# Kernel tuning notes

Measured on AMD Instinct MI355X. Metric: run time of the kernel, lower is better.

Reference implementation:

```python
"""Hybrid diffusion / flow-matching backbone: DEPTH layers over a joint [context prefix ; latent tokens] stream.
Each layer: adaLN-modulated RMSNorm, one combined input projection feeding three parallel bidirectional
token mixers (RWKV-7 time mixing, chunked GLA, chunked Gated DeltaNet), each branch projected to D_MODEL and
merged by per-channel sigmoid gates, one output projection, gated residual; then adaLN RMSNorm + squared-ReLU
MLP, gated residual. Context tokens share all weights, are modulated by c_ctx, read only context; every
recurrent latent scan starts from the final context state of the same direction.
Inputs: x (BATCH, SEQ, D_MODEL), c (BATCH, D_MODEL), ctx (BATCH, CTX_LEN, D_MODEL), c_ctx (D_MODEL,),
per-layer weights stacked on a leading DEPTH axis. Output: (BATCH, SEQ, D_MODEL) latent stream.
"""
import math
import jax, jax.numpy as jnp
from jax import lax
import numpy as np

D_MODEL = 1024
BATCH = 1
SEQ = 16384
DEPTH = 4

GRID_W = 64
CTX_LEN = 256
CHUNK = 64
N_BRANCH = 3
BRANCH_W = D_MODEL // 2
NORM_EPS = 1e-6
RW_HEAD = 64
RW_HEADS = BRANCH_W // RW_HEAD
RW_DECAY_LORA = 64
RW_A_LORA = 64
RW_G_LORA = 128
RW_GN_EPS = 64e-5
GLA_HEADS = 4
GLA_DK = 64
GLA_DV = BRANCH_W // GLA_HEADS
GLA_GATE_LORA = 16
GLA_GATE_NORM = 16.0
GDN_HEADS = 4
GDN_HEAD = BRANCH_W // GDN_HEADS
GDN_CONV = 5
MLP_HIDDEN = 4 * D_MODEL
RW_COLS = 3 * BRANCH_W + 2 * RW_DECAY_LORA + 2 * RW_A_LORA + RW_G_LORA
GLA_COLS = 2 * GLA_HEADS * GLA_DK + 2 * BRANCH_W + 2 * GLA_GATE_LORA
GDN_COLS = 4 * BRANCH_W + 4 * GDN_HEADS
GATE_COLS = N_BRANCH * D_MODEL
IN_COLS = RW_COLS + GLA_COLS + GDN_COLS + GATE_COLS


def _split(t, sizes):
    return jnp.split(t, np.cumsum(sizes)[:-1].tolist(), axis=-1)


def rmsnorm(t, g):
    tf = t.astype(jnp.float32)
    tf = tf * lax.rsqrt(jnp.mean(tf * tf, axis=-1, keepdims=True) + NORM_EPS)
    return (tf * g.astype(jnp.float32)).astype(t.dtype)


def l2norm(t):
    tf = t.astype(jnp.float32)
    return tf * lax.rsqrt(jnp.sum(tf * tf, axis=-1, keepdims=True) + 1e-12)


def seg_flip(t, n_ctx):
    return jnp.concatenate([jnp.flip(t[:, :n_ctx], 1), jnp.flip(t[:, n_ctx:], 1)], axis=1)


def dir_stack(t_fwd, t_bwd, n_ctx):
    return jnp.stack([t_fwd, seg_flip(t_bwd, n_ctx)], axis=0)


def dir_pair(t, n_ctx):
    return dir_stack(t[:, :, 0], t[:, :, 1], n_ctx)


def dir_merge(o, n_ctx):
    return o[0] + seg_flip(o[1], n_ctx)


def _centred_dwconv(t, w):
    k = w.shape[0]
    pad = k // 2
    n = t.shape[1]
    tp = jnp.pad(t, ((0, 0), (pad, pad), (0, 0)))
    out = tp[:, 0:n] * w[0]
    for i in range(1, k):
        out = out + tp[:, i:i + n] * w[i]
    return out


def seg_dwconv(t, w, n_ctx):
    return jnp.concatenate([_centred_dwconv(t[:, :n_ctx], w), _centred_dwconv(t[:, n_ctx:], w)], axis=1)


def to_colmajor(t, n_ctx, rows):
    lat = t[:, n_ctx:]
    b, n = lat.shape[:2]
    tail = lat.shape[2:]
    lat = lat.reshape((b, rows, GRID_W) + tail).swapaxes(1, 2).reshape((b, n) + tail)
    return jnp.concatenate([t[:, :n_ctx], lat], axis=1)


def from_colmajor(t, n_ctx, rows):
    lat = t[:, n_ctx:]
    b, n = lat.shape[:2]
    tail = lat.shape[2:]
    lat = lat.reshape((b, GRID_W, rows) + tail).swapaxes(1, 2).reshape((b, n) + tail)
    return jnp.concatenate([t[:, :n_ctx], lat], axis=1)


def seg_modulate(t, n_ctx, shift_c, scale_c, shift_l, scale_l):
    tc = t[:, :n_ctx] * (1 + scale_c) + shift_c
    tl = t[:, n_ctx:] * (1 + scale_l[:, None]) + shift_l[:, None]
    return jnp.concatenate([tc, tl], axis=1)


def seg_gate(t, n_ctx, gate_c, gate_l):
    return jnp.concatenate([t[:, :n_ctx] * gate_c, t[:, n_ctx:] * gate_l[:, None]], axis=1)


def rwkv7_scan(r, w, k, v, kk, b):
    '''RWKV-7 generalized delta rule, inputs (2, B, L, H, N) float32, scanned along L.
    S_t = S_{t-1} (diag(w_t) - kk_t^T b_t) + v_t k_t^T ; y_t = S_t r_t  (S: value x key).'''
    def step(s, inp):
        r_t, w_t, k_t, v_t, kk_t, b_t = inp
        sa = jnp.einsum('zbhvk,zbhk->zbhv', s, kk_t)
        s = s * w_t[..., None, :] - sa[..., :, None] * b_t[..., None, :] + v_t[..., :, None] * k_t[..., None, :]
        return s, jnp.einsum('zbhvk,zbhk->zbhv', s, r_t)
    nd, bsz, _, h, n = r.shape
    s0 = jnp.zeros((nd, bsz, h, n, n), jnp.float32)
    xs = tuple(jnp.moveaxis(t, 2, 0) for t in (r, w, k, v, kk, b))
    _, y = lax.scan(step, s0, xs)
    return jnp.moveaxis(y, 0, 2)


def gla_chunked(q, k, v, log_a):
    '''GLA: S_t = diag(a_t) S_{t-1} + k_t v_t^T, o_t = q_t S_t. q,k,log_a (2,B,L,H,K); v (2,B,L,H,V).'''
    nd, bsz, L, h, dk = q.shape
    dv = v.shape[-1]
    n = L // CHUNK
    cs = lambda t: t.reshape(nd, bsz, n, CHUNK, h, t.shape[-1])
    q, k, v, log_a = cs(q), cs(k), cs(v), cs(log_a)
    bcum = jnp.cumsum(log_a, axis=3)
    b_end = bcum[:, :, :, -1:]
    q_dec = q * jnp.exp(bcum)
    k_inv = k * jnp.exp(-bcum)
    k_end = k * jnp.exp(b_end - bcum)
    causal = jnp.tril(jnp.ones((CHUNK, CHUNK), jnp.float32))
    att = jnp.einsum('zbnthk,zbnshk->zbnhts', q_dec, k_inv) * causal
    o_intra = jnp.einsum('zbnhts,zbnshv->zbnthv', att, v)
    decay_end = jnp.exp(b_end[:, :, :, 0])

    def step(s, inp):
        q_c, k_c, v_c, dec = inp
        o = jnp.einsum('zbthk,zbhkv->zbthv', q_c, s)
        s = s * dec[..., None] + jnp.einsum('zbshk,zbshv->zbhkv', k_c, v_c)
        return s, o
    s0 = jnp.zeros((nd, bsz, h, dk, dv), jnp.float32)
    xs = tuple(jnp.moveaxis(t, 2, 0) for t in (q_dec, k_end, v, decay_end))
    _, o_inter = lax.scan(step, s0, xs)
    return (o_intra + jnp.moveaxis(o_inter, 0, 2)).reshape(nd, bsz, L, h, dv)


def gated_delta_chunked(q, k, v, g, beta):
    '''Gated delta rule: S_t = exp(g_t)(I - b_t k_t k_t^T) S_{t-1} + b_t k_t v_t^T, o_t = q_t S_t.
    q,k (2,B,L,H,K), v (2,B,L,H,V), g,beta (2,B,L,H). Chunked WY form.'''
    nd, bsz, L, h, dk = q.shape
    dv = v.shape[-1]
    n = L // CHUNK
    heads_first = lambda t: jnp.moveaxis(t.reshape(nd, bsz, n, CHUNK, h, -1), 4, 3)
    q, k, v = heads_first(q), heads_first(k), heads_first(v)
    g = jnp.moveaxis(g.reshape(nd, bsz, n, CHUNK, h), 4, 3)
    beta = jnp.moveaxis(beta.reshape(nd, bsz, n, CHUNK, h), 4, 3)
    gam = jnp.cumsum(g, axis=-1)
    incl = jnp.tril(jnp.ones((CHUNK, CHUNK), bool))
    strict = jnp.tril(jnp.ones((CHUNK, CHUNK), bool), -1)
    diff = gam[..., :, None] - gam[..., None, :]
    decay = jnp.where(incl, jnp.exp(jnp.where(incl, diff, 0.0)), 0.0)
    kk = jnp.einsum('zbnhtk,zbnhsk->zbnhts', k, k)
    a_mat = jnp.eye(CHUNK, dtype=jnp.float32) + jnp.where(strict, beta[..., :, None] * kk * decay, 0.0)
    u = lax.linalg.triangular_solve(a_mat, beta[..., None] * v, left_side=True, lower=True, unit_diagonal=True)
    wk = lax.linalg.triangular_solve(a_mat, (beta * jnp.exp(gam))[..., None] * k, left_side=True, lower=True, unit_diagonal=True)
    qk = jnp.einsum('zbnhtk,zbnhsk->zbnhts', q, k) * decay
    q_dec = q * jnp.exp(gam)[..., None]
    k_end = k * jnp.exp(gam[..., -1:] - gam)[..., None]
    dec_end = jnp.exp(gam[..., -1])

    def step(s, inp):
        u_c, wk_c, qk_c, qd_c, ke_c, de_c = inp
        w_c = u_c - jnp.einsum('zbhsk,zbhkv->zbhsv', wk_c, s)
        o = jnp.einsum('zbhtk,zbhkv->zbhtv', qd_c, s) + jnp.einsum('zbhts,zbhsv->zbhtv', qk_c, w_c)
        s = s * de_c[..., None, None] + jnp.einsum('zbhsk,zbhsv->zbhkv', ke_c, w_c)
        return s, o
    s0 = jnp.zeros((nd, bsz, h, dk, dv), jnp.float32)
    xs = tuple(jnp.moveaxis(t, 2, 0) for t in (u, wk, qk, q_dec, k_end, dec_end))
    _, o = lax.scan(step, s0, xs)
    o = jnp.moveaxis(o, 0, 2)
    return jnp.moveaxis(o, 3, 4).reshape(nd, bsz, L, h, dv)


def rwkv7_branch(p, n_ctx, w0, w2, a0, a2, g2, k_k, k_a, r_k, ln_w, ln_b):
    bsz, L, _ = p.shape
    H, N = RW_HEADS, RW_HEAD
    f32 = jnp.float32
    r, k, v, wl, al, gl = _split(p, [BRANCH_W] * 3 + [2 * RW_DECAY_LORA, 2 * RW_A_LORA, RW_G_LORA])
    wl = wl.reshape(bsz, L, 2, RW_DECAY_LORA)
    al = al.reshape(bsz, L, 2, RW_A_LORA)
    w = -jax.nn.softplus(-(w0 + jnp.einsum('blze,zec->blzc', jnp.tanh(wl), w2))) - 0.5
    decay = jnp.exp(-jnp.exp(w.astype(f32)))
    a = jax.nn.sigmoid(a0 + jnp.einsum('blze,zec->blzc', al, a2)).astype(f32)
    g = jax.nn.sigmoid(gl) @ g2
    kk = l2norm((k * k_k).reshape(bsz, L, H, N))
    k_dir = (k[:, :, None] * (1 + (a - 1) * k_a)).reshape(bsz, L, 2, H, N)
    b_dir = kk[:, :, None] * a.reshape(bsz, L, 2, H, N)
    r_h = r.reshape(bsz, L, H, N).astype(f32)
    v_h = v.reshape(bsz, L, H, N).astype(f32)
    y = rwkv7_scan(dir_stack(r_h, r_h, n_ctx), dir_pair(decay.reshape(bsz, L, 2, H, N), n_ctx),
                   dir_pair(k_dir, n_ctx), dir_stack(v_h, v_h, n_ctx), dir_stack(kk, kk, n_ctx),
                   dir_pair(b_dir, n_ctx))
    y = dir_merge(y, n_ctx)
    mu = jnp.mean(y, axis=-1, keepdims=True)
    var = jnp.mean(jnp.square(y - mu), axis=-1, keepdims=True)
    y = (y - mu) * lax.rsqrt(var + RW_GN_EPS) * ln_w.reshape(H, N) + ln_b.reshape(H, N)
    bonus = jnp.einsum('blhn,blzhn,hn->blh', r_h, k_dir, r_k)[..., None] * v_h
    y = (y + bonus).reshape(bsz, L, BRANCH_W)
    return (y * g.astype(f32)).astype(p.dtype)


def gla_branch(p, n_ctx, rows, a2, ab, norm_g):
    bsz, L, _ = p.shape
    H, K, V = GLA_HEADS, GLA_DK, GLA_DV
    f32 = jnp.float32
    q, k, v, og, al = _split(p, [H * K, H * K, H * V, H * V, 2 * GLA_GATE_LORA])
    z = jnp.einsum('blze,zek->blzk', al.reshape(bsz, L, 2, GLA_GATE_LORA), a2) + ab
    log_a = (jax.nn.log_sigmoid(z.astype(f32)) / GLA_GATE_NORM).reshape(bsz, L, 2, H, K)
    q = q.reshape(bsz, L, H, K).astype(f32) * K ** -0.5
    k = k.reshape(bsz, L, H, K).astype(f32)
    v = v.reshape(bsz, L, H, V).astype(f32)
    q, k, v, log_a = (to_colmajor(t, n_ctx, rows) for t in (q, k, v, log_a))
    o = gla_chunked(dir_stack(q, q, n_ctx), dir_stack(k, k, n_ctx), dir_stack(v, v, n_ctx), dir_pair(log_a, n_ctx))
    o = from_colmajor(dir_merge(o, n_ctx), n_ctx, rows)
    o = rmsnorm(o, norm_g) * jax.nn.silu(og.reshape(bsz, L, H, V).astype(f32))
    return o.reshape(bsz, L, BRANCH_W).astype(p.dtype)


def gdn_branch(p, n_ctx, conv_w, a_log, dt_bias, norm_g):
    bsz, L, _ = p.shape
    H, K = GDN_HEADS, GDN_HEAD
    f32 = jnp.float32
    qkv, zg, a, b = _split(p, [3 * BRANCH_W, BRANCH_W, 2 * H, 2 * H])
    qkv = jax.nn.silu(seg_dwconv(qkv, conv_w, n_ctx))
    q, k, v = _split(qkv, [BRANCH_W] * 3)
    q = l2norm(q.reshape(bsz, L, H, K)) * K ** -0.5
    k = l2norm(k.reshape(bsz, L, H, K))
    v = v.reshape(bsz, L, H, K).astype(f32)
    g = -jnp.exp(a_log.astype(f32)) * jax.nn.softplus((a.reshape(bsz, L, 2, H) + dt_bias).astype(f32))
    beta = jax.nn.sigmoid(b.reshape(bsz, L, 2, H).astype(f32))
    o = gated_delta_chunked(dir_stack(q, q, n_ctx), dir_stack(k, k, n_ctx), dir_stack(v, v, n_ctx),
                            dir_pair(g, n_ctx), dir_pair(beta, n_ctx))
    o = dir_merge(o, n_ctx)
    o = rmsnorm(o, norm_g) * jax.nn.silu(zg.reshape(bsz, L, H, K).astype(f32))
    return o.reshape(bsz, L, BRANCH_W).astype(p.dtype)


def sq_relu_mlp(t, w1, w2):
    return jnp.square(jax.nn.relu(t @ w1)) @ w2


def setup_inputs(seed: int = 0) -> dict:
    key = jax.random.key(seed)
    keys = list(jax.random.split(key, 40))

    def nrm(shape, scale):
        return jax.random.normal(keys.pop(), shape, jnp.float32) * scale

    def uni(shape, lo, hi):
        return jax.random.uniform(keys.pop(), shape, jnp.float32, lo, hi)

    D, NL = D_MODEL, DEPTH
    dt = jnp.exp(uni((NL, 2, GDN_HEADS), math.log(1e-3), math.log(1e-1)))
    return {
        'x': nrm((BATCH, SEQ, D), 1.0),
        'c': nrm((BATCH, D), 1.0),
        'ctx': nrm((BATCH, CTX_LEN, D), 1.0),
        'c_ctx': nrm((D,), 1.0),
        'w_mod': nrm((NL, D, 6 * D), 0.02),
        'b_mod': nrm((NL, 6 * D), 0.01),
        'norm1_g': 1.0 + nrm((NL, D), 0.02),
        'w_in': nrm((NL, D, IN_COLS), D ** -0.5),
        'rw_mu': uni((NL, 2, RW_COLS), 0.0, 0.5),
        'rw_w0': uni((NL, 2, BRANCH_W), -6.0, -1.0),
        'rw_w2': nrm((NL, 2, RW_DECAY_LORA, BRANCH_W), 0.1),
        'rw_a0': nrm((NL, 2, BRANCH_W), 0.1),
        'rw_a2': nrm((NL, 2, RW_A_LORA, BRANCH_W), RW_A_LORA ** -0.5),
        'rw_g2': nrm((NL, RW_G_LORA, BRANCH_W), RW_G_LORA ** -0.5),
        'rw_kk': 0.85 + nrm((NL, BRANCH_W), 0.02),
        'rw_ka': 1.0 + nrm((NL, BRANCH_W), 0.02),
        'rw_rk': nrm((NL, RW_HEADS, RW_HEAD), 0.1),
        'rw_ln_w': 1.0 + nrm((NL, BRANCH_W), 0.02),
        'rw_ln_b': nrm((NL, BRANCH_W), 0.01),
        'gla_a2': nrm((NL, 2, GLA_GATE_LORA, GLA_HEADS * GLA_DK), GLA_GATE_LORA ** -0.5),
        'gla_ab': uni((NL, 2, GLA_HEADS * GLA_DK), 0.5, 3.0),
        'gla_norm_g': 1.0 + nrm((NL, GLA_DV), 0.02),
        'gdn_conv': nrm((NL, GDN_CONV, 3 * BRANCH_W), GDN_CONV ** -0.5),
        'gdn_a_log': jnp.log(uni((NL, 2, GDN_HEADS), 1.0, 16.0)),
        'gdn_dt_bias': dt + jnp.log(-jnp.expm1(-dt)),
        'gdn_norm_g': 1.0 + nrm((NL, GDN_HEAD), 0.02),
        'w_branch': nrm((NL, N_BRANCH, BRANCH_W, D), BRANCH_W ** -0.5),
        'w_out': nrm((NL, D, D), D ** -0.5),
        'norm2_g': 1.0 + nrm((NL, D), 0.02),
        'w_mlp1': nrm((NL, D, MLP_HIDDEN), D ** -0.5),
        'w_mlp2': nrm((NL, MLP_HIDDEN, D), MLP_HIDDEN ** -0.5),
        'final_g': 1.0 + nrm((D,), 0.02),
    }


def reference(x, c, ctx, c_ctx, w_mod, b_mod, norm1_g, w_in, rw_mu, rw_w0, rw_w2, rw_a0, rw_a2, rw_g2,
              rw_kk, rw_ka, rw_rk, rw_ln_w, rw_ln_b, gla_a2, gla_ab, gla_norm_g, gdn_conv, gdn_a_log,
              gdn_dt_bias, gdn_norm_g, w_branch, w_out, norm2_g, w_mlp1, w_mlp2, final_g):
    bsz, n_lat, dm = x.shape
    rows = n_lat // GRID_W
    n_ctx = ctx.shape[1]
    h = jnp.concatenate([ctx, x], axis=1)
    for l in range(DEPTH):
        m_lat = jnp.split(jax.nn.silu(c) @ w_mod[l] + b_mod[l], 6, axis=-1)
        m_ctx = jnp.split(jax.nn.silu(c_ctx) @ w_mod[l] + b_mod[l], 6, axis=-1)
        hn = seg_modulate(rmsnorm(h, norm1_g[l]), n_ctx, m_ctx[0], m_ctx[1], m_lat[0], m_lat[1])
        p = hn @ w_in[l]
        p_rw, p_gla, p_gdn, p_gate = _split(p, [RW_COLS, GLA_COLS, GDN_COLS, GATE_COLS])
        mu = rw_mu[l]
        p_rw = seg_dwconv(p_rw, jnp.stack([mu[0], 1 - mu[0] - mu[1], mu[1]]), n_ctx)
        y_rw = rwkv7_branch(p_rw, n_ctx, rw_w0[l], rw_w2[l], rw_a0[l], rw_a2[l], rw_g2[l], rw_kk[l],
                            rw_ka[l], rw_rk[l], rw_ln_w[l], rw_ln_b[l])
        y_gla = gla_branch(p_gla, n_ctx, rows, gla_a2[l], gla_ab[l], gla_norm_g[l])
        y_gdn = gdn_branch(p_gdn, n_ctx, gdn_conv[l], gdn_a_log[l], gdn_dt_bias[l], gdn_norm_g[l])
        branches = jnp.stack([y_rw, y_gla, y_gdn], axis=2)
        gates = jax.nn.sigmoid(p_gate).reshape(bsz, -1, N_BRANCH, dm)
        merged = jnp.sum(jnp.einsum('blgc,gcd->blgd', branches, w_branch[l]) * gates, axis=2)
        mix = merged @ w_out[l]
        if l < DEPTH - 1:
            h = h + seg_gate(mix, n_ctx, m_ctx[2], m_lat[2])
            hn = seg_modulate(rmsnorm(h, norm2_g[l]), n_ctx, m_ctx[3], m_ctx[4], m_lat[3], m_lat[4])
            h = h + seg_gate(sq_relu_mlp(hn, w_mlp1[l], w_mlp2[l]), n_ctx, m_ctx[5], m_lat[5])
        else:
            h = h[:, n_ctx:] + mix[:, n_ctx:] * m_lat[2][:, None]
            hn = rmsnorm(h, norm2_g[l]) * (1 + m_lat[4][:, None]) + m_lat[3][:, None]
            h = h + sq_relu_mlp(hn, w_mlp1[l], w_mlp2[l]) * m_lat[5][:, None]
    return rmsnorm(h, final_g)
```

## Files before the change

kernel.hip:

```cpp
#include <hip/hip_runtime.h>
#include <hip/hip_cooperative_groups.h>
#include <cstdio>
#include <cstdint>
namespace cg = cooperative_groups;

#define LAS __attribute__((address_space(3)))
typedef unsigned short bf16_t;
typedef short bf16x8 __attribute__((ext_vector_type(8)));
typedef float f32x4 __attribute__((ext_vector_type(4)));
typedef float f32x2 __attribute__((ext_vector_type(2)));
typedef unsigned u32x4 __attribute__((ext_vector_type(4)));
typedef unsigned u32x2 __attribute__((ext_vector_type(2)));

constexpr int L = 16640, NCTX = 256, NLAT = 16384, DM = 1024, BW = 512, DEPTH = 4;
constexpr int IN_COLS = 8624;
constexpr int NMAIN = 5888;
constexpr int NWIN = 8960;
constexpr int R_LD = 2048, PG_LD = 3840;
constexpr int GLA_Q = 0, GLA_K = 256, GLA_V = 512, GLA_OG = 1024, GLA_AL = 1536;
constexpr int GDN_QKV = 1568, GDN_ZG = 3104, GDN_A = 3616, GDN_B = 3624;
constexpr int YRW_COL = 1568;

constexpr size_t al256(size_t x) { return (x + 255) & ~(size_t)255; }
constexpr size_t OFF_MOD = 0;
constexpr size_t OFF_H = al256(OFF_MOD + (size_t)4 * 2 * 6144 * 4);
constexpr size_t OFF_HN = OFF_H + (size_t)L * 1024 * 4;
constexpr size_t OFF_WIN = OFF_HN + (size_t)L * 1024 * 2;
constexpr size_t OFF_R = OFF_WIN + (size_t)NWIN * 1024 * 2;
constexpr size_t OFF_PG = OFF_R + (size_t)L * R_LD * 2;
constexpr size_t OFF_B = OFF_PG + (size_t)L * PG_LD * 2;
constexpr size_t OFF_RWG = OFF_B + (size_t)L * 4096 * 2;
constexpr size_t OFF_BONUS = OFF_RWG + (size_t)L * 512 * 2;
constexpr size_t OFF_GLAD = OFF_BONUS + (size_t)L * 8 * 4;
constexpr size_t OFF_GDNC = OFF_GLAD + (size_t)L * 512 * 2;
constexpr size_t OFF_GDNGB = OFF_GDNC + (size_t)L * 1536 * 2;
constexpr size_t OFF_XL = OFF_GDNGB + (size_t)L * 16 * 4;
constexpr size_t OFF_WL = OFF_XL + (size_t)L * 512 * 2;
constexpr size_t OFF_BAR = OFF_WL + (size_t)2560 * 512 * 2;
constexpr size_t WS_END = OFF_BAR + 16384;
constexpr size_t OFF_WBR = OFF_R;
constexpr size_t OFF_WOUT = OFF_WBR + (size_t)3 * 1024 * 512 * 2;
constexpr size_t OFF_W1 = OFF_WOUT + (size_t)1024 * 1024 * 2;
constexpr size_t OFF_W2 = OFF_W1 + (size_t)4096 * 1024 * 2;

constexpr int LDS_BYTES = 131072 + 16;

struct P { const float* in[32]; float* out; unsigned char* ws; };
enum { I_X = 0, I_C, I_CTX, I_CCTX, I_WMOD, I_BMOD, I_N1G, I_WIN, I_RWMU, I_RWW0, I_RWW2, I_RWA0, I_RWA2, I_RWG2, I_RWKK, I_RWKA, I_RWRK,
       I_RWLNW, I_RWLNB, I_GLAA2, I_GLAAB, I_GLANG, I_GDNCONV, I_GDNALOG, I_GDNDT, I_GDNNG, I_WBR, I_WOUT, I_N2G, I_W1, I_W2, I_FINALG };

__device__ __forceinline__ float bf2f(bf16_t b) { return __uint_as_float(((unsigned)b) << 16); }
__device__ __forceinline__ unsigned pk2(float lo, float hi) { unsigned r; asm("v_cvt_pk_bf16_f32 %0, %1, %2" : "=v"(r) : "v"(lo), "v"(hi)); return r; }
__device__ __forceinline__ bf16_t f2bf(float f) { return (bf16_t)(pk2(f, 0.f) & 0xffffu); }
__device__ __forceinline__ float sigmoid_(float x) { return 1.f / (1.f + __expf(-x)); }
__device__ __forceinline__ float silu_(float x) { return x / (1.f + __expf(-x)); }
__device__ __forceinline__ float softplus_(float x) { return fmaxf(x, 0.f) + log1pf(__expf(-fabsf(x))); }
template <int CTRL> __device__ __forceinline__ float dpp_(float x) { return __int_as_float(__builtin_amdgcn_update_dpp(0, __float_as_int(x), CTRL, 0xF, 0xF, true)); }
__device__ __forceinline__ float reduce8(float x) { x += dpp_<0xB1>(x); x += dpp_<0x4E>(x); x += dpp_<0x141>(x); return x; }
__device__ __forceinline__ float reduce16(float x) { x = reduce8(x); x += dpp_<0x140>(x); return x; }
__device__ __forceinline__ float wave_sum(float v) {
    v = reduce16(v);
    const float r0 = __int_as_float(__builtin_amdgcn_readlane(__float_as_int(v), 0)), r1 = __int_as_float(__builtin_amdgcn_readlane(__float_as_int(v), 16));
    const float r2 = __int_as_float(__builtin_amdgcn_readlane(__float_as_int(v), 32)), r3 = __int_as_float(__builtin_amdgcn_readlane(__float_as_int(v), 48));
    return (r0 + r1) + (r2 + r3);
}

__device__ __forceinline__ int otid() { int t = threadIdx.x; asm volatile("" : "+v"(t)); return t; }
__device__ __forceinline__ int osgpr(int x) { asm volatile("" : "+s"(x)); return x; }
namespace pg8 {
constexpr int BM = 256, BK = 64, HALF = 128, HTB = HALF * BK * 2, STAGE_BYTES = 8 * HTB, NXCD = 8, WGM = 8;
__host__ __device__ __forceinline__ int lds_byte(int r, int c) { const int st = (r >> 4) * 2 + (c >> 5), rr = r & 15, cc = c & 31, ob = rr * 64 + cc * 2; return st * 1024 + (ob ^ (((ob >> 9) & 1) << 5)); }
__host__ __device__ __forceinline__ void stage_rc(int b, int& R, int& C) { const int st = b / 1024, sb = b % 1024, swz = sb ^ (((sb >> 9) & 1) << 5); R = (st >> 1) * 16 + swz / 64; C = (st & 1) * 32 + (swz % 64) / 2; }
struct Unit { int pm, pn, k0; };
struct Gemm { const bf16_t* A; const bf16_t* Bt; int M, N, K, nt; };
struct StaticOrder {
    int nM, nN, nwg, G, c, pm0;
    __host__ __device__ void init(int M, int N, int G_, int c_, int pm0_ = 0) { nM = M / BM; nN = N / BM; nwg = nM * nN; G = G_; c = c_; pm0 = pm0_; }
    __host__ __device__ bool next(int i, Unit& u) const {
        const long Lx = (long)i * G + c; if (Lx >= nwg) return false;
        int wgid = (int)Lx; { const int q = nwg / NXCD, r = nwg % NXCD, xcd = wgid % NXCD, off = wgid / NXCD; wgid = (xcd < r ? xcd * (q + 1) : r * (q + 1) + (xcd - r) * q) + off; }
        const int nig = WGM * nN, gid = wgid / nig, fm = gid * WGM, gsz = (nM - fm) < WGM ? (nM - fm) : WGM;
        u.pm = pm0 + fm + ((wgid % nig) % gsz); u.pn = (wgid % nig) / gsz; u.k0 = 0; return true;
    }
};
struct SplitOrder {
    int nN, nunits, G, c, nt;
    __host__ __device__ void init(int N, int K, int nt_, int G_, int c_) { nN = N / BM; nt = nt_; nunits = nN * (K / BK / nt_); G = G_; c = c_; }
    __host__ __device__ bool next(int i, Unit& u) const {
        const int idx = i * G + c; if (idx >= nunits) return false;
        u.pm = 0; u.pn = idx % nN; u.k0 = (idx / nN) * nt; return true;
    }
};
template <class Epi, class Ord>
__device__ __forceinline__ void gemm_phase(LAS unsigned char* lds, const Gemm g, const Ord& S, const Epi& E) {
#ifdef NO_GEMM
    return;
#endif
    const int tid = otid(), wid = __builtin_amdgcn_readfirstlane(tid >> 6), lane = tid & 63, wr = wid >> 2, wc = wid & 3, fr = lane & 15, fq = lane >> 4;
    const int K = g.K, nt = g.nt;
    unsigned voffA[2];
#pragma unroll
    for (int i = 0; i < 2; ++i) { int R, C; stage_rc(tid * 16 + i * 8192, R, C); voffA[i] = (unsigned)(R * K + C) * 2u; }
    const size_t kstep = (size_t)(BK * 2);
    const size_t hstep = (size_t)HALF * K * 2;
    const size_t tstep = 2 * hstep;
    const unsigned ldsw = (unsigned)wid * 1024u;
    const int aoff = lds_byte(wr * 64 + fr, fq * 8), boff = lds_byte(wc * 32 + fr, fq * 8);
#define PG8_SA(b, h) (((b) * 2 + (h)) * HTB)
#define PG8_SB(b, h) ((4 + (b) * 2 + (h)) * HTB)
#define PG8_STAGE(bufoff, gbase, voff) do { _Pragma("unroll") for (int _i = 0; _i < 2; ++_i) \
        __builtin_amdgcn_global_load_lds((const unsigned*)((const char*)(gbase) + (voff)[_i]), (LAS unsigned*)(lds + (bufoff) + ldsw + _i * 8192), 16, 0, 0); } while (0)
#define PG8_LDA(dst, b, h) do { _Pragma("unroll") for (int m = 0; m < 4; ++m) _Pragma("unroll") for (int k = 0; k < 2; ++k) dst[m][k] = *(const LAS bf16x8*)(lds + PG8_SA(b, h) + aoff + m * 2048 + k * 1024); } while (0)
#define PG8_LDB(dst, b, h) do { _Pragma("unroll") for (int n = 0; n < 2; ++n) _Pragma("unroll") for (int k = 0; k < 2; ++k) dst[n][k] = *(const LAS bf16x8*)(lds + PG8_SB(b, h) + boff + n * 2048 + k * 1024); } while (0)
#define PG8_MMA(ai, bj, At, Bt) do { __builtin_amdgcn_s_setprio(1); _Pragma("unroll") for (int m = 0; m < 4; ++m) _Pragma("unroll") for (int n = 0; n < 2; ++n) _Pragma("unroll") for (int k = 0; k < 2; ++k) \
        acc[ai][bj][m][n] = __builtin_amdgcn_mfma_f32_16x16x32_bf16(Bt[n][k], At[m][k], acc[ai][bj][m][n], 0, 0, 0); __builtin_amdgcn_s_setprio(0); } while (0)
#define PG8_WAIT_V(n) asm volatile("s_waitcnt vmcnt(" #n ")" ::: "memory")
#define PG8_WAIT_L(n) asm volatile("s_waitcnt lgkmcnt(" #n ")" ::: "memory")
#define PG8_BAR __builtin_amdgcn_s_barrier()
#define PG8_SCHED __builtin_amdgcn_sched_barrier(0)
    Unit cur, nxt; int ui = 0;
    if (!S.next(0, cur)) return;
    f32x4 acc[2][2][4][2];
#pragma unroll
    for (int a = 0; a < 2; ++a)
#pragma unroll
        for (int b = 0; b < 2; ++b)
#pragma unroll
            for (int m = 0; m < 4; ++m)
#pragma unroll
                for (int n = 0; n < 2; ++n) acc[a][b][m][n] = (f32x4){0.f, 0.f, 0.f, 0.f};
    bf16x8 At[4][2], B0[2][2], B1[2][2];
    const size_t kstep0 = (size_t)(BK * 2);
    const char* cA = (const char*)g.A + (size_t)cur.pm * tstep + (size_t)cur.k0 * kstep0; const char* cB = (const char*)g.Bt + (size_t)cur.pn * tstep + (size_t)cur.k0 * kstep0;
    PG8_STAGE(PG8_SB(0, 0), cB, voffA); PG8_STAGE(PG8_SA(0, 0), cA, voffA); PG8_STAGE(PG8_SB(0, 1), cB + hstep, voffA); PG8_STAGE(PG8_SA(0, 1), cA + hstep, voffA);
    if (wr == 1) PG8_BAR;
    PG8_WAIT_V(4); PG8_BAR;
    PG8_STAGE(PG8_SB(1, 0), cB + kstep, voffA); PG8_STAGE(PG8_SA(1, 0), cA + kstep, voffA); PG8_STAGE(PG8_SB(1, 1), cB + hstep + kstep, voffA);
    PG8_WAIT_V(6); PG8_BAR;
    for (;;) {
        const bool has_next = S.next(ui + 1, nxt);
        const char* nA = has_next ? (const char*)g.A + (size_t)nxt.pm * tstep + (size_t)nxt.k0 * kstep0 : cA; const char* nB = has_next ? (const char*)g.Bt + (size_t)nxt.pn * tstep + (size_t)nxt.k0 * kstep0 : cB;
        for (int t = 0; t < nt; t += 2) {
            const bool last = (t == nt - 2);
            const char* a1 = cA + (size_t)(t + 1) * kstep;
            const char* a2 = last ? nA : cA + (size_t)(t + 2) * kstep; const char* b2 = last ? nB : cB + (size_t)(t + 2) * kstep;
            const char* a3 = a2 + kstep; const char* b3 = b2 + kstep;
            PG8_LDB(B0, 0, 0); PG8_SCHED; PG8_LDA(At, 0, 0); PG8_STAGE(PG8_SA(1, 1), a1 + hstep, voffA);
            PG8_WAIT_L(8); PG8_BAR; PG8_WAIT_L(0); PG8_MMA(0, 0, At, B0); PG8_BAR; PG8_SCHED;
            PG8_LDB(B1, 0, 1); PG8_STAGE(PG8_SB(0, 0), b2, voffA);
            PG8_BAR; PG8_WAIT_L(0); PG8_MMA(0, 1, At, B1); PG8_BAR;
            PG8_LDA(At, 0, 1); PG8_STAGE(PG8_SA(0, 0), a2, voffA);
            PG8_BAR; PG8_WAIT_L(0); PG8_MMA(1, 0, At, B0); PG8_BAR; PG8_SCHED;
            PG8_STAGE(PG8_SB(0, 1), b2 + hstep, voffA);
            PG8_WAIT_V(6); PG8_BAR; PG8_MMA(1, 1, At, B1); PG8_BAR;
            PG8_LDB(B0, 1, 0); PG8_SCHED; PG8_LDA(At, 1, 0); PG8_STAGE(PG8_SA(0, 1), a2 + hstep, voffA);
            PG8_WAIT_L(8); PG8_BAR; PG8_WAIT_L(0); PG8_MMA(0, 0, At, B0); PG8_BAR; PG8_SCHED;
            PG8_LDB(B1, 1, 1); PG8_STAGE(PG8_SB(1, 0), b3, voffA);
            PG8_BAR; PG8_WAIT_L(0); PG8_MMA(0, 1, At, B1); PG8_BAR;
            PG8_LDA(At, 1, 1); PG8_STAGE(PG8_SA(1, 0), a3, voffA);
            PG8_BAR; PG8_WAIT_L(0); PG8_MMA(1, 0, At, B0); PG8_BAR; PG8_SCHED;
            PG8_STAGE(PG8_SB(1, 1), b3 + hstep, voffA);
            PG8_WAIT_V(6); PG8_BAR; PG8_MMA(1, 1, At, B1); PG8_BAR;
        }
        E(acc, cur, wr, wc, fr, fq);
        if (!has_next) break;
#pragma unroll
        for (int a = 0; a < 2; ++a)
#pragma unroll
            for (int b = 0; b < 2; ++b)
#pragma unroll
                for (int m = 0; m < 4; ++m)
#pragma unroll
                    for (int n = 0; n < 2; ++n) acc[a][b][m][n] = (f32x4){0.f, 0.f, 0.f, 0.f};
        cur = nxt; cA = nA; cB = nB; ++ui;
    }
    PG8_WAIT_V(0);
    if (wr == 0) PG8_BAR;
    PG8_BAR;
#undef PG8_SA
#undef PG8_SB
#undef PG8_STAGE
#undef PG8_LDA
#undef PG8_LDB
#undef PG8_MMA
#undef PG8_WAIT_V
#undef PG8_WAIT_L
#undef PG8_BAR
#undef PG8_SCHED
}
}
using pg8::Unit;

#define EPI_LOOP_ROWS for (int ai = 0; ai < 2; ++ai) for (int m = 0; m < 4; ++m)
#define EPI_LOOP_COLS for (int bj = 0; bj < 2; ++bj) for (int n = 0; n < 2; ++n)
struct EpiInMain {
    bf16_t* R; bf16_t* PG;
    __device__ __forceinline__ void operator()(const f32x4 (&acc)[2][2][4][2], const Unit& u, int wr, int wc, int fr, int fq) const {
        bf16_t* dst; int ld, c0;
        if (u.pn < 8) { dst = R; ld = R_LD; c0 = u.pn * 256; } else { dst = PG; ld = PG_LD; c0 = (u.pn - 8) * 256; }
        const int row0 = u.pm * 256 + wr * 64 + fr, col0 = c0 + wc * 32 + 4 * fq;
#pragma unroll
        EPI_LOOP_ROWS { bf16_t* rowp = dst + (size_t)(row0 + ai * 128 + m * 16) * ld + col0;
#pragma unroll
            EPI_LOOP_COLS { const f32x4 v = acc[ai][bj][m][n]; *(u32x2*)(rowp + bj * 128 + n * 16) = (u32x2){pk2(v[0], v[1]), pk2(v[2], v[3])}; } }
    }
};
struct EpiGates {
    bf16_t* G;
    __device__ __forceinline__ void operator()(const f32x4 (&acc)[2][2][4][2], const Unit& u, int wr, int wc, int fr, int fq) const {
        const int row0 = u.pm * 256 + wr * 64 + fr, col0 = u.pn * 256 + wc * 32 + 4 * fq;
#pragma unroll
        EPI_LOOP_ROWS { bf16_t* rowp = G + (size_t)(row0 + ai * 128 + m * 16) * 3072 + col0;
#pragma unroll
            EPI_LOOP_COLS { const f32x4 v = acc[ai][bj][m][n];
                *(u32x2*)(rowp + bj * 128 + n * 16) = (u32x2){pk2(sigmoid_(v[0]), sigmoid_(v[1])), pk2(sigmoid_(v[2]), sigmoid_(v[3]))}; } }
    }
};
template <int GI> struct EpiBranch {
    const bf16_t* G; float* MG; bf16_t* MB;
    __device__ __forceinline__ void operator()(const f32x4 (&acc)[2][2][4][2], const Unit& u, int wr, int wc, int fr, int fq) const {
        const int row0 = u.pm * 256 + wr * 64 + fr, col0 = u.pn * 256 + wc * 32 + 4 * fq;
#pragma unroll
        EPI_LOOP_ROWS { const size_t row = (size_t)(row0 + ai * 128 + m * 16);
#pragma unroll
            EPI_LOOP_COLS { const int col = col0 + bj * 128 + n * 16; const f32x4 v = acc[ai][bj][m][n];
                const u32x2 gq = *(const u32x2*)(G + row * 3072 + GI * 1024 + col);
                f32x4 gv = (f32x4){__uint_as_float(gq[0] << 16), __uint_as_float(gq[0] & 0xffff0000u), __uint_as_float(gq[1] << 16), __uint_as_float(gq[1] & 0xffff0000u)};
                f32x4 r = v * gv;
                if (GI > 0) r += *(const f32x4*)(MG + row * 1024 + col);
                if (GI < 2) *(f32x4*)(MG + row * 1024 + col) = r;
                else *(u32x2*)(MB + row * 1024 + col) = (u32x2){pk2(r[0], r[1]), pk2(r[2], r[3])}; } }
    }
};
struct EpiResid {
    float* H; const float* gate_lat; const float* gate_ctx;
    __device__ __forceinline__ void operator()(const f32x4 (&acc)[2][2][4][2], const Unit& u, int wr, int wc, int fr, int fq) const {
        const int row0 = u.pm * 256 + wr * 64 + fr, col0 = u.pn * 256 + wc * 32 + 4 * fq;
        const float* gp = (u.pm == 0) ? gate_ctx : gate_lat;
        f32x4 gv[2][2];
#pragma unroll
        EPI_LOOP_COLS gv[bj][n] = *(const f32x4*)(gp + col0 + bj * 128 + n * 16);
#pragma unroll
        EPI_LOOP_ROWS { float* rowp = H + (size_t)(row0 + ai * 128 + m * 16) * 1024 + col0;
#pragma unroll
            EPI_LOOP_COLS { f32x4* q = (f32x4*)(rowp + bj * 128 + n * 16); *q = *q + acc[ai][bj][m][n] * gv[bj][n]; } }
    }
};
struct EpiLora {
    bf16_t* B; bf16_t* RWG; const float* w0; const float* a0;
    __device__ __forceinline__ void operator()(const f32x4 (&acc)[2][2][4][2], const Unit& u, int wr, int wc, int fr, int fq) const {
        const int row0 = u.pm * 256 + wr * 64 + fr, blk = u.pn >> 1, cbase = (u.pn & 1) * 256 + wc * 32 + 4 * fq;
        f32x4 bv[2][2];
#pragma unroll
        EPI_LOOP_COLS { const int cc = cbase + bj * 128 + n * 16;
            bv[bj][n] = blk < 2 ? *(const f32x4*)(w0 + blk * 512 + cc) : (blk < 4 ? *(const f32x4*)(a0 + (blk - 2) * 512 + cc) : (f32x4){0.f, 0.f, 0.f, 0.f}); }
        bf16_t* dst; int ld;
        if (blk < 2) { dst = B + 3072 + blk * 512; ld = 4096; } else if (blk < 4) { dst = B + 2048 + (blk - 2) * 512; ld = 4096; } else { dst = RWG; ld = 512; }
#pragma unroll
        EPI_LOOP_ROWS { bf16_t* rowp = dst + (size_t)(row0 + ai * 128 + m * 16) * ld + cbase;
#pragma unroll
            EPI_LOOP_COLS { f32x4 v = acc[ai][bj][m][n] + bv[bj][n];
                if (blk < 2) {
#pragma unroll
                    for (int j = 0; j < 4; ++j) { const float x = -v[j]; const float sp = fmaxf(x, 0.f) + __logf(1.f + __expf(-fabsf(x))); v[j] = 1.f - __expf(-__expf(-sp - 0.5f)); }
                } else if (blk < 4) {
#pragma unroll
                    for (int j = 0; j < 4; ++j) v[j] = sigmoid_(v[j]);
                }
                *(u32x2*)(rowp + bj * 128 + n * 16) = (u32x2){pk2(v[0], v[1]), pk2(v[2], v[3])}; } }
    }
};
struct EpiResidAtomic {
    float* H; const float* gate_ctx;
    __device__ __forceinline__ void operator()(const f32x4 (&acc)[2][2][4][2], const Unit& u, int wr, int wc, int fr, int fq) const {
        const int row0 = u.pm * 256 + wr * 64 + fr, col0 = u.pn * 256 + wc * 32 + 4 * fq;
        const float* gp = gate_ctx + col0;
#pragma unroll
        EPI_LOOP_ROWS { float* rowp = H + (size_t)(row0 + ai * 128 + m * 16) * 1024 + col0;
#pragma unroll
            EPI_LOOP_COLS { const f32x4 v = acc[ai][bj][m][n] * *(const f32x4*)(gp + bj * 128 + n * 16); float* q = rowp + bj * 128 + n * 16;
                unsafeAtomicAdd(q, v[0]); unsafeAtomicAdd(q + 1, v[1]); unsafeAtomicAdd(q + 2, v[2]); unsafeAtomicAdd(q + 3, v[3]); }
            asm volatile("" ::: "memory"); }
    }
};
struct EpiMlp1 {
    bf16_t* U;
    __device__ __forceinline__ void operator()(const f32x4 (&acc)[2][2][4][2], const Unit& u, int wr, int wc, int fr, int fq) const {
        const int row0 = u.pm * 256 + wr * 64 + fr, col0 = u.pn * 256 + wc * 32 + 4 * fq;
#pragma unroll
        EPI_LOOP_ROWS { bf16_t* rowp = U + (size_t)(row0 + ai * 128 + m * 16) * 4096 + col0;
#pragma unroll
            EPI_LOOP_COLS { f32x4 v = acc[ai][bj][m][n];
#pragma unroll
                for (int j = 0; j < 4; ++j) { const float t = fmaxf(v[j], 0.f); v[j] = t * t; }
                *(u32x2*)(rowp + bj * 128 + n * 16) = (u32x2){pk2(v[0], v[1]), pk2(v[2], v[3])}; } }
    }
};

__device__ __forceinline__ void convert_T(const float* src, int ld, int K, int n0, int ncols, bf16_t* dst, LAS float* tile, int wg, int nwg) {
    const int ntn = (ncols + 63) >> 6, ntk = K >> 6, tid = otid();
    for (int t = wg; t < ntn * ntk; t += nwg) {
        const int tn = t / ntk, tk = t - tn * ntk, k0 = tk * 64, nb = tn * 64;
#pragma unroll
        for (int i = 0; i < 2; ++i) { const int idx = tid + i * 512, kk = idx >> 4, n4 = (idx & 15) * 4;
            f32x4 v = (f32x4){0.f, 0.f, 0.f, 0.f};
            if (nb + n4 < ncols) v = *(const f32x4*)(src + (size_t)(k0 + kk) * ld + n0 + nb + n4);
            tile[kk * 65 + n4 + 0] = v[0]; tile[kk * 65 + n4 + 1] = v[1]; tile[kk * 65 + n4 + 2] = v[2]; tile[kk * 65 + n4 + 3] = v[3]; }
        __syncthreads();
        { const int nn = tid >> 3, k8 = (tid & 7) * 8;
          if (nb + nn < ncols) { const LAS float* s = tile + k8 * 65 + nn;
              u32x4 o; o[0] = pk2(s[0], s[65]); o[1] = pk2(s[130], s[195]); o[2] = pk2(s[260], s[325]); o[3] = pk2(s[390], s[455]);
              *(u32x4*)(dst + (size_t)(nb + nn) * K + k0 + k8) = o; } }
        __syncthreads();
    }
}

__device__ __forceinline__ void phase_mod(const P& p, LAS unsigned char* lds) {
    const float* c = p.in[I_C]; const float* cc = p.in[I_CCTX]; const float* wm = p.in[I_WMOD]; const float* bm = p.in[I_BMOD];
    float* MOD = (float*)(p.ws + OFF_MOD);
    LAS float* red = (LAS float*)lds;
    const int tid = otid();
    for (int blk = blockIdx.x; blk < 256; blk += gridDim.x) {
        const int l = blk >> 6, col0 = (blk & 63) * 96;
        if (tid < 384) {
            const int cgp = tid % 24, ks = tid / 24;
            f32x4 a0 = (f32x4){0.f, 0.f, 0.f, 0.f}, a1 = a0;
            const float* w = wm + (size_t)l * 1024 * 6144 + col0 + cgp * 4;
#pragma unroll 8
            for (int k = ks * 64; k < ks * 64 + 64; ++k) {
                const f32x4 wv = *(const f32x4*)(w + (size_t)k * 6144);
                const float s0 = silu_(c[k]), s1 = silu_(cc[k]);
                a0 += wv * s0; a1 += wv * s1;
            }
            LAS f32x4* r4 = (LAS f32x4*)red;
            r4[(ks * 24 + cgp) * 2 + 0] = a0; r4[(ks * 24 + cgp) * 2 + 1] = a1;
        }
        __syncthreads();
        if (tid < 192) {
            const int col = tid % 96, s = tid / 96;
            float sum = 0.f;
#pragma unroll
            for (int k2 = 0; k2 < 16; ++k2) sum += red[((k2 * 24 + (col >> 2)) * 2 + s) * 4 + (col & 3)];
            MOD[((size_t)l * 2 + s) * 6144 + col0 + col] = sum + bm[l * 6144 + col0 + col];
        }
        __syncthreads();
    }
}

template <bool FROM_INPUT>
__device__ __forceinline__ void phase_norm(const P& p, int l, const float* gamma, int shift_idx, int scale_idx) {
    float* H = (float*)(p.ws + OFF_H); bf16_t* HN = (bf16_t*)(p.ws + OFF_HN);
    const float* MOD = (const float*)(p.ws + OFF_MOD) + (size_t)l * 2 * 6144;
    const int tid_ = otid(); const int wave = tid_ >> 6, lane = tid_ & 63;
    for (int row = blockIdx.x * 8 + wave; row < L; row += gridDim.x * 8) {
        const float* src = FROM_INPUT ? (row < NCTX ? p.in[I_CTX] + (size_t)row * 1024 : p.in[I_X] + (size_t)(row - NCTX) * 1024) : H + (size_t)row * 1024;
        f32x4 v[4]; float ss = 0.f;
#pragma unroll
        for (int j = 0; j < 4; ++j) { v[j] = *(const f32x4*)(src + j * 256 + lane * 4); ss += (v[j][0] * v[j][0] + v[j][1] * v[j][1]) + (v[j][2] * v[j][2] + v[j][3] * v[j][3]); }
        ss = wave_sum(ss);
        const float rstd = rsqrtf(ss * (1.f / 1024.f) + 1e-6f);
        const float* m = MOD + (row < NCTX ? 6144 : 0);
#pragma unroll
        for (int j = 0; j < 4; ++j) { const int col = j * 256 + lane * 4;
            const f32x4 g = *(const f32x4*)(gamma + col), sh = *(const f32x4*)(m + shift_idx * 1024 + col), sc = *(const f32x4*)(m + scale_idx * 1024 + col);
            const f32x4 o = v[j] * rstd * g * (sc + 1.f) + sh;
            *(u32x2*)(HN + (size_t)row * 1024 + col) = (u32x2){pk2(o[0], o[1]), pk2(o[2], o[3])};
            if (FROM_INPUT) *(f32x4*)(H + (size_t)row * 1024 + col) = v[j]; }
    }
}

constexpr int TT = 13;
__device__ __forceinline__ void phase_prep(const P& p, int l, LAS unsigned char* lds) {
    const bf16_t* R = (const bf16_t*)(p.ws + OFF_R); const bf16_t* PG = (const bf16_t*)(p.ws + OFF_PG);
    bf16_t* B = (bf16_t*)(p.ws + OFF_B); bf16_t* XL = (bf16_t*)(p.ws + OFF_XL);
    bf16_t* GLAD = (bf16_t*)(p.ws + OFF_GLAD); bf16_t* GDNC = (bf16_t*)(p.ws + OFF_GDNC); float* GDNGB = (float*)(p.ws + OFF_GDNGB);
    const float* mu = p.in[I_RWMU] + (size_t)l * 2 * 1920;
    const float* kkw = p.in[I_RWKK] + l * 512;
    const float* ga2 = p.in[I_GLAA2] + (size_t)l * 2 * 16 * 256; const float* gab = p.in[I_GLAAB] + l * 512;
    const float* cw = p.in[I_GDNCONV] + (size_t)l * 5 * 1536; const float* alog = p.in[I_GDNALOG] + l * 8; const float* dtb = p.in[I_GDNDT] + l * 8;
    LAS float* gal = (LAS float*)lds;
    LAS float* red = gal + TT * 32;
    const int tid = otid(), wave = tid >> 6;
    const int c = tid;
    const int gz = tid >> 8, gk = tid & 255;
    for (int tile = blockIdx.x; tile < L / TT; tile += gridDim.x) {
        const int t0 = tile * TT;
        if (tid < TT * 32) { const int tt = tid >> 5, e = tid & 31; gal[tt * 32 + e] = bf2f(PG[(size_t)(t0 + tt) * PG_LD + GLA_AL + e]); }
        {
            float xr[TT + 2], xk[TT + 2], xv[TT + 2], xe[TT + 2];
#pragma unroll
            for (int i = 0; i < TT + 2; ++i) { const int rr = t0 - 1 + i;
                if (rr >= 0 && rr < L) { const bf16_t* rp = R + (size_t)rr * R_LD + c; xr[i] = bf2f(rp[0]); xk[i] = bf2f(rp[512]); xv[i] = bf2f(rp[1024]); xe[i] = (c < 384) ? bf2f(rp[1536]) : 0.f; }
                else { xr[i] = 0.f; xk[i] = 0.f; xv[i] = 0.f; xe[i] = 0.f; } }
            const float mr0 = mu[c], mr1 = mu[1920 + c], mk0 = mu[512 + c], mk1 = mu[1920 + 512 + c], mv0 = mu[1024 + c], mv1 = mu[1920 + 1024 + c];
            const float me0 = (c < 384) ? mu[1536 + c] : 0.f, me1 = (c < 384) ? mu[1920 + 1536 + c] : 0.f;
            const float kkc = kkw[c];
#pragma unroll
            for (int tt = 0; tt < TT; ++tt) {
                const int t = t0 + tt;
                const float hp = (t != 0 && t != NCTX) ? 1.f : 0.f, hn = (t != NCTX - 1 && t != L - 1) ? 1.f : 0.f;
                const float r = mr0 * hp * xr[tt] + (1.f - mr0 - mr1) * xr[tt + 1] + mr1 * hn * xr[tt + 2];
                const float k = mk0 * hp * xk[tt] + (1.f - mk0 - mk1) * xk[tt + 1] + mk1 * hn * xk[tt + 2];
                const float v = mv0 * hp * xv[tt] + (1.f - mv0 - mv1) * xv[tt + 1] + mv1 * hn * xv[tt + 2];
                float e = me0 * hp * xe[tt] + (1.f - me0 - me1) * xe[tt + 1] + me1 * hn * xe[tt + 2];
                if (c < 128) e = tanhf(e); else if (c >= 256 && c < 384) e = sigmoid_(e); else if (c >= 384) e = 0.f;
                const float kr = k * kkc;
                const float ssq = wave_sum(kr * kr);
                bf16_t* bp = B + (size_t)t * 4096 + c;
                bp[0] = f2bf(r); bp[512] = f2bf(k); bp[1024] = f2bf(v); bp[1536] = f2bf(kr * rsqrtf(ssq + 1e-12f));
                XL[(size_t)t * 512 + c] = f2bf(e);
            }
        }
        __syncthreads();
        {
        float ga2v[16];
#pragma unroll
        for (int e = 0; e < 16; ++e) ga2v[e] = ga2[(gz * 16 + e) * 256 + gk];
        const float gabv = gab[gz * 256 + gk];
#pragma unroll
        for (int tt = 0; tt < TT; ++tt) {
            float zv = gabv;
#pragma unroll
            for (int e = 0; e < 16; ++e) zv += gal[tt * 32 + gz * 16 + e] * ga2v[e];
            const float la = -softplus_(-zv) * (1.f / 16.f);
            GLAD[(size_t)(t0 + tt) * 512 + tid] = f2bf(-expm1f(la));
        }
        }
        {
            float cwv[5], xv[TT + 4];
#pragma unroll
            for (int i = 0; i < 5; ++i) cwv[i] = cw[i * 1536 + 1024 + c];
#pragma unroll
            for (int i = 0; i < TT + 4; ++i) { const int rr = t0 - 2 + i; xv[i] = (rr >= 0 && rr < L) ? bf2f(PG[(size_t)rr * PG_LD + GDN_QKV + 1024 + c]) : 0.f; }
#pragma unroll
            for (int tt = 0; tt < TT; ++tt) { const int t = t0 + tt; float sv = 0.f;
#pragma unroll
                for (int i = 0; i < 5; ++i) { const int rr = t + i - 2; const bool ok_ = (rr >= 0) && (rr < L) && ((rr < NCTX) == (t < NCTX)); if (ok_) sv += xv[tt + i] * cwv[i]; }
                GDNC[(size_t)t * 1536 + 1024 + c] = f2bf(silu_(sv)); }
        }
        float oq[TT], ok[TT];
        {
            float cwq[5], cwk[5], xq[TT + 4], xk[TT + 4];
#pragma unroll
            for (int i = 0; i < 5; ++i) { cwq[i] = cw[i * 1536 + c]; cwk[i] = cw[i * 1536 + 512 + c]; }
#pragma unroll
            for (int i = 0; i < TT + 4; ++i) { const int rr = t0 - 2 + i;
                if (rr >= 0 && rr < L) { const bf16_t* rp = PG + (size_t)rr * PG_LD + GDN_QKV + c; xq[i] = bf2f(rp[0]); xk[i] = bf2f(rp[512]); } else { xq[i] = 0.f; xk[i] = 0.f; } }
#pragma unroll
            for (int tt = 0; tt < TT; ++tt) {
                const int t = t0 + tt; float sq = 0.f, sk = 0.f;
#pragma unroll
                for (int i = 0; i < 5; ++i) { const int rr = t + i - 2; const bool ok_ = (rr >= 0) && (rr < L) && ((rr < NCTX) == (t < NCTX));
                    if (ok_) { sq += xq[tt + i] * cwq[i]; sk += xk[tt + i] * cwk[i]; } }
                oq[tt] = silu_(sq); ok[tt] = silu_(sk);
                const float pq = wave_sum(oq[tt] * oq[tt]), pk = wave_sum(ok[tt] * ok[tt]);
                if ((tid & 63) == 0) { red[(tt * 8 + wave) * 2 + 0] = pq; red[(tt * 8 + wave) * 2 + 1] = pk; }
            }
        }
        __syncthreads();
#pragma unroll
        for (int tt = 0; tt < TT; ++tt) {
            const int w0i = (wave >> 1) * 2;
            const float ssq = red[(tt * 8 + w0i) * 2 + 0] + red[(tt * 8 + w0i + 1) * 2 + 0], ssk = red[(tt * 8 + w0i) * 2 + 1] + red[(tt * 8 + w0i + 1) * 2 + 1];
            bf16_t* gp = GDNC + (size_t)(t0 + tt) * 1536 + c;
            gp[0] = f2bf(oq[tt] * rsqrtf(ssq + 1e-12f) * 0.08838834764831845f); gp[512] = f2bf(ok[tt] * rsqrtf(ssk + 1e-12f));
        }
        if (tid < TT * 16) { const int tt = tid >> 4, j = tid & 15, t = t0 + tt;
            float o;
            if (j < 8) { const float a = bf2f(PG[(size_t)t * PG_LD + GDN_A + j]); o = __expf(-__expf(alog[j]) * softplus_(a + dtb[j])); }
            else o = sigmoid_(bf2f(PG[(size_t)t * PG_LD + GDN_B + (j - 8)]));
            GDNGB[t * 16 + j] = o; }
        __syncthreads();
    }
}
__device__ __forceinline__ void build_wl(const P& p, int l, int wg, int nwg) {
    const float* w2 = p.in[I_RWW2] + (size_t)l * 2 * 64 * 512; const float* a2 = p.in[I_RWA2] + (size_t)l * 2 * 64 * 512; const float* g2 = p.in[I_RWG2] + (size_t)l * 128 * 512;
    bf16_t* WL = (bf16_t*)(p.ws + OFF_WL);
    const int tid = otid();
    for (int it = wg * 512 + tid; it < 2560 * 64; it += nwg * 512) {
        const int kc = it / 2560, n = it - kc * 2560, k0 = kc * 8, blk = n >> 9, cc = n & 511;
        const float* src = nullptr; int kb = 0, kn = 0;
        if (blk == 0) { src = w2; kb = 0; kn = 64; } else if (blk == 1) { src = w2 + 64 * 512; kb = 64; kn = 64; }
        else if (blk == 2) { src = a2; kb = 128; kn = 64; } else if (blk == 3) { src = a2 + 64 * 512; kb = 192; kn = 64; }
        else { src = g2; kb = 256; kn = 128; }
        float v[8];
#pragma unroll
        for (int j = 0; j < 8; ++j) { const int k = k0 + j - kb; v[j] = (k >= 0 && k < kn) ? src[(size_t)k * 512 + cc] : 0.f; }
        u32x4 o; o[0] = pk2(v[0], v[1]); o[1] = pk2(v[2], v[3]); o[2] = pk2(v[4], v[5]); o[3] = pk2(v[6], v[7]);
        *(u32x4*)(WL + (size_t)n * 512 + k0) = o;
    }
}

constexpr int TB = 32, NBLK = L / TB;
__device__ __forceinline__ int tok_seq(int z, int j) { return z == 0 ? j : (j < NCTX ? NCTX - 1 - j : L - 1 - (j - NCTX)); }
__device__ __forceinline__ int tok_gla(int z, int j) {
    if (j < NCTX) return z == 0 ? j : NCTX - 1 - j;
    const int jj = j - NCTX, pp = z == 0 ? jj : NLAT - 1 - jj;
    return NCTX + (pp & 255) * 64 + (pp >> 8);
}

template <int NCW> struct ScanRole {
    bool cons, prod; int ct;
    __device__ __forceinline__ ScanRole(int tid) {
        const int w = tid >> 6, lane = tid & 63;
        if (NCW == 4) { cons = w < 4; prod = !cons; ct = tid & 255; }
        else { cons = w < 2; prod = (w & 2) != 0; ct = cons ? tid : ((((w >> 2) << 1) | (w & 1)) * 64 + lane); }
    }
};
__device__ __forceinline__ float rowpair_sum(float x) {
    const unsigned u = __float_as_uint(x); auto r = __builtin_amdgcn_permlane16_swap(u, u, false, false);
    return __uint_as_float(r[0]) + __uint_as_float(r[1]);
}
#define SCAN_BARRIER() asm volatile("s_waitcnt lgkmcnt(0)\n\ts_barrier" ::: "memory")
__device__ __forceinline__ float bfraw2f(unsigned short b) { return __uint_as_float(((unsigned)b) << 16); }
__device__ __forceinline__ f32x4 bf4(u32x2 r) { return (f32x4){__uint_as_float(r[0] << 16), __uint_as_float(r[0] & 0xffff0000u), __uint_as_float(r[1] << 16), __uint_as_float(r[1] & 0xffff0000u)}; }

__device__ __forceinline__ void scan_rwkv(const P& p, int l, int unit, LAS unsigned char* lds) {
    const int z = unit >> 5, h = (unit >> 2) & 7, rq = unit & 3;
    const bf16_t* B = (const bf16_t*)(p.ws + OFF_B); bf16_t* Y = (bf16_t*)(p.ws + OFF_PG) + YRW_COL + z * 512 + h * 64 + rq * 16;
    const float* kaw = p.in[I_RWKA] + l * 512 + h * 64;
    LAS float* vec = (LAS float*)lds;
    LAS float* vv = vec + 2 * TB * 320;
    LAS float* yo = vv + 2 * TB * 16;
    const int tid = otid(); const ScanRole<4> role(tid); const int ct = role.ct; const bool prod = role.prod, cons = role.cons;
    u32x2 pr[2], pk[2], pkk[2], pa[2], pw[2]; unsigned short pv[2];
    const f32x4 kac4 = *(const f32x4*)(kaw + (ct & 15) * 4);
    auto p_load = [&](int blk) {
#pragma unroll
        for (int i = 0; i < 2; ++i) { const int idx = ct + i * 256, s = idx >> 4, n4 = idx & 15; const int t = tok_seq(z, blk * TB + s);
            const bf16_t* bp = B + (size_t)t * 4096 + h * 64 + n4 * 4;
            pr[i] = *(const u32x2*)(bp); pk[i] = *(const u32x2*)(bp + 512); pkk[i] = *(const u32x2*)(bp + 1536); pa[i] = *(const u32x2*)(bp + 2048 + z * 512); pw[i] = *(const u32x2*)(bp + 3072 + z * 512); }
#pragma unroll
        for (int i = 0; i < 2; ++i) { const int idx = ct + i * 256, s = idx >> 4, r = idx & 15; const int t = tok_seq(z, blk * TB + s); pv[i] = B[(size_t)t * 4096 + 1024 + h * 64 + rq * 16 + r]; }
    };
    auto p_write = [&](int buf) {
#pragma unroll
        for (int i = 0; i < 2; ++i) { const int idx = ct + i * 256, s = idx >> 4, n4 = idx & 15;
            LAS float* d = vec + ((buf * TB + s) * 16 + n4) * 20;
            const f32x4 kk = bf4(pkk[i]), a = bf4(pa[i]);
            *(LAS f32x4*)(d) = kk; *(LAS f32x4*)(d + 4) = 1.f - bf4(pw[i]); *(LAS f32x4*)(d + 8) = kk * a;
            *(LAS f32x4*)(d + 12) = bf4(pk[i]) * ((a - 1.f) * kac4 + 1.f); *(LAS f32x4*)(d + 16) = bf4(pr[i]); }
#pragma unroll
        for (int i = 0; i < 2; ++i) vv[buf * TB * 16 + ct + i * 256] = bfraw2f(pv[i]);
    };
    auto p_yout = [&](int blk) {
        const int buf = blk & 1;
#pragma unroll
        for (int i = 0; i < 2; ++i) { const int idx = ct + i * 256, s = idx >> 4, r = idx & 15; const int t = tok_seq(z, blk * TB + s);
            const f32x4 y0 = *(const LAS f32x4*)(yo + (buf * TB * 16 + idx) * 8), y1 = *(const LAS f32x4*)(yo + (buf * TB * 16 + idx) * 8 + 4);
            Y[(size_t)t * PG_LD + r] = f2bf(((y0[0] + y0[1]) + (y0[2] + y0[3])) + ((y1[0] + y1[1]) + (y1[2] + y1[3]))); }
    };
    const int irow = (ct >> 4) & 15, ks = ct & 15;
    f32x2 S0 = (f32x2){0.f, 0.f}, S1 = S0;
    struct Vx { f32x4 kk, w, b, k, r; float v; };
    auto c_ld = [&](Vx& x, int buf, int s) {
        const LAS float* d = vec + ((buf * TB + s) * 16 + ks) * 20;
        x.kk = *(const LAS f32x4*)(d); x.w = *(const LAS f32x4*)(d + 4); x.b = *(const LAS f32x4*)(d + 8); x.k = *(const LAS f32x4*)(d + 12);
        x.r = *(const LAS f32x4*)(d + 16); x.v = vv[(buf * TB + s) * 16 + irow];
    };
    float sa = 0.f;
    auto c_step = [&](const Vx& x, const f32x4& kkn, int buf, int s) {
        const f32x2 vv2 = (f32x2){x.v, x.v}, nsa = (f32x2){-sa, -sa};
        S0 = S0 * (f32x2){x.w[0], x.w[1]} + (vv2 * (f32x2){x.k[0], x.k[1]} + nsa * (f32x2){x.b[0], x.b[1]});
        S1 = S1 * (f32x2){x.w[2], x.w[3]} + (vv2 * (f32x2){x.k[2], x.k[3]} + nsa * (f32x2){x.b[2], x.b[3]});
        const f32x2 y2 = S0 * (f32x2){x.r[0], x.r[1]} + S1 * (f32x2){x.r[2], x.r[3]};
        const f32x2 s2 = S0 * (f32x2){kkn[0], kkn[1]} + S1 * (f32x2){kkn[2], kkn[3]};
        float yp = y2[0] + y2[1], sp = s2[0] + s2[1];
        yp += dpp_<0xB1>(yp); sp += dpp_<0xB1>(sp); sp += dpp_<0x4E>(sp);
        sp += dpp_<0x141>(sp); sp += dpp_<0x140>(sp);
        sa = sp;
        yo[((buf * TB + s) * 16 + irow) * 8 + (ks >> 1)] = yp;
    };
    if (prod) { p_load(0); p_write(0); p_load(1); }
    SCAN_BARRIER();
    for (int b = 0; b < NBLK; ++b) {
        if (prod) {
            if (b + 1 < NBLK) p_write((b + 1) & 1);
            if (b + 2 < NBLK) p_load(b + 2);
            if (b > 0) p_yout(b - 1);
        } else if (cons) {
            const int buf = b & 1;
            Vx xa, xb;
            c_ld(xa, buf, 0);
            { const f32x2 s2 = S0 * (f32x2){xa.kk[0], xa.kk[1]} + S1 * (f32x2){xa.kk[2], xa.kk[3]}; sa = reduce16(s2[0] + s2[1]); }
#pragma unroll
            for (int s = 0; s < TB; s += 2) {
                c_ld(xb, buf, s + 1); c_step(xa, xb.kk, buf, s);
                c_ld(xa, buf, s + 2);
                c_step(xb, xa.kk, buf, s + 1);
            }
        }
        SCAN_BARRIER();
    }
    if (prod) p_yout(NBLK - 1);
    SCAN_BARRIER();
}

__device__ __forceinline__ void scan_gla(const P& p, int l, int unit, LAS unsigned char* lds) {
    const int z = unit >> 4, h = (unit >> 2) & 3, cb = unit & 3;
    const bf16_t* PG = (const bf16_t*)(p.ws + OFF_PG); const bf16_t* GLAD = (const bf16_t*)(p.ws + OFF_GLAD);
    bf16_t* O = (bf16_t*)(p.ws + OFF_R) + z * 512 + h * 128 + cb * 32;
    LAS float* vec = (LAS float*)lds;
    LAS float* vv = vec + 2 * TB * 192;
    LAS float* yo = vv + 2 * TB * 32;
    const int tid = otid(); const ScanRole<4> role(tid); const int ct = role.ct; const bool prod = role.prod, cons = role.cons;
    unsigned short pq[8], pk[8], pa[8], pv[4];
    auto p_load = [&](int blk) {
#pragma unroll
        for (int i = 0; i < 8; ++i) { const int idx = ct + i * 256, s = idx >> 6, n = idx & 63; const int t = tok_gla(z, blk * TB + s);
            const bf16_t* bp = PG + (size_t)t * PG_LD + h * 64 + n;
            pq[i] = bp[GLA_Q]; pk[i] = bp[GLA_K]; pa[i] = GLAD[(size_t)t * 512 + z * 256 + h * 64 + n]; }
#pragma unroll
        for (int i = 0; i < 4; ++i) { const int idx = ct + i * 256, s = idx >> 5, r = idx & 31; const int t = tok_gla(z, blk * TB + s);
            pv[i] = PG[(size_t)t * PG_LD + GLA_V + h * 128 + cb * 32 + r]; }
    };
    auto p_write = [&](int buf) {
#pragma unroll
        for (int i = 0; i < 8; ++i) { const int idx = ct + i * 256, s = idx >> 6, n = idx & 63;
            LAS float* d = vec + ((buf * TB + s) * 8 + (n >> 3)) * 24 + (n & 7);
            d[0] = bfraw2f(pq[i]) * 0.125f; d[8] = bfraw2f(pk[i]); d[16] = 1.f - bfraw2f(pa[i]); }
#pragma unroll
        for (int i = 0; i < 4; ++i) vv[buf * TB * 32 + ct + i * 256] = bfraw2f(pv[i]);
    };
    auto p_yout = [&](int blk) {
        const int buf = blk & 1;
#pragma unroll
        for (int i = 0; i < 4; ++i) { const int idx = ct + i * 256, s = idx >> 5, r = idx & 31; const int t = tok_gla(z, blk * TB + s);
            const f32x4 y0 = *(const LAS f32x4*)(yo + (buf * TB * 32 + idx) * 4);
            O[(size_t)t * R_LD + r] = f2bf((y0[0] + y0[1]) + (y0[2] + y0[3])); }
    };
    const int icol = (ct >> 3) & 31, ks = ct & 7;
    f32x2 S[4];
#pragma unroll
    for (int j = 0; j < 4; ++j) S[j] = (f32x2){0.f, 0.f};
    struct Vx { f32x4 q0, q1, k0, k1, a0, a1; float v; };
    auto c_ld = [&](Vx& x, int buf, int s) {
        const LAS float* d = vec + ((buf * TB + s) * 8 + ks) * 24;
        x.q0 = *(const LAS f32x4*)(d); x.q1 = *(const LAS f32x4*)(d + 4); x.k0 = *(const LAS f32x4*)(d + 8); x.k1 = *(const LAS f32x4*)(d + 12);
        x.a0 = *(const LAS f32x4*)(d + 16); x.a1 = *(const LAS f32x4*)(d + 20); x.v = vv[(buf * TB + s) * 32 + icol];
    };
    auto c_upd = [&](const Vx& x) -> float {
        const f32x2 vv2 = (f32x2){x.v, x.v};
        S[0] = S[0] * (f32x2){x.a0[0], x.a0[1]} + vv2 * (f32x2){x.k0[0], x.k0[1]};
        S[1] = S[1] * (f32x2){x.a0[2], x.a0[3]} + vv2 * (f32x2){x.k0[2], x.k0[3]};
        S[2] = S[2] * (f32x2){x.a1[0], x.a1[1]} + vv2 * (f32x2){x.k1[0], x.k1[1]};
        S[3] = S[3] * (f32x2){x.a1[2], x.a1[3]} + vv2 * (f32x2){x.k1[2], x.k1[3]};
        const f32x2 y2 = (S[0] * (f32x2){x.q0[0], x.q0[1]} + S[1] * (f32x2){x.q0[2], x.q0[3]}) + (S[2] * (f32x2){x.q1[0], x.q1[1]} + S[3] * (f32x2){x.q1[2], x.q1[3]});
        return y2[0] + y2[1];
    };
    if (prod) { p_load(0); p_write(0); p_load(1); }
    SCAN_BARRIER();
    for (int b = 0; b < NBLK; ++b) {
        if (prod) {
            if (b + 1 < NBLK) p_write((b + 1) & 1);
            if (b + 2 < NBLK) p_load(b + 2);
            if (b > 0) p_yout(b - 1);
        } else if (cons) {
            const int buf = b & 1;
            Vx xa, xb;
            c_ld(xa, buf, 0);
#pragma unroll
            for (int s = 0; s < TB; s += 2) {
                c_ld(xb, buf, s + 1);
                float ya = c_upd(xa);
                c_ld(xa, buf, s + 2);
                float yb = c_upd(xb);
                ya += dpp_<0xB1>(ya); yb += dpp_<0xB1>(yb);
                yo[((buf * TB + s) * 32 + icol) * 4 + (ks >> 1)] = ya; yo[((buf * TB + s + 1) * 32 + icol) * 4 + (ks >> 1)] = yb;
            }
        }
        SCAN_BARRIER();
    }
    if (prod) p_yout(NBLK - 1);
    SCAN_BARRIER();
}

__device__ __forceinline__ void scan_gdn(const P& p, int l, int unit, LAS unsigned char* lds) {
    const int z = unit >> 6, h = (unit >> 4) & 3, cb = unit & 15;
    const bf16_t* GDNC = (const bf16_t*)(p.ws + OFF_GDNC); const float* GDNGB = (const float*)(p.ws + OFF_GDNGB);
    bf16_t* O = (bf16_t*)(p.ws + OFF_R) + 1024 + z * 512 + h * 128 + cb * 8;
    LAS float* vec = (LAS float*)lds;
    LAS float* vv = vec + 2 * TB * 384;
    LAS float* sc = vv + 2 * TB * 8;
    LAS float* yo = sc + 2 * TB * 2;
    const int tid = otid(); const ScanRole<4> role(tid); const int ct = role.ct; const bool prod = role.prod, cons = role.cons;
    u32x2 pq[4], pk[4]; unsigned short pv; float psc = 0.f;
    auto p_load = [&](int blk) {
#pragma unroll
        for (int i = 0; i < 4; ++i) { const int idx = ct + i * 256, s = idx >> 5, n4 = idx & 31; const int t = tok_seq(z, blk * TB + s);
            const bf16_t* bp = GDNC + (size_t)t * 1536 + h * 128 + n4 * 4;
            pq[i] = *(const u32x2*)(bp); pk[i] = *(const u32x2*)(bp + 512); }
        { const int s = ct >> 3, r = ct & 7; const int t = tok_seq(z, blk * TB + s); pv = GDNC[(size_t)t * 1536 + 1024 + h * 128 + cb * 8 + r]; }
        if (ct < 64) { const int s = ct >> 1, w = ct & 1; const int t = tok_seq(z, blk * TB + s); psc = GDNGB[t * 16 + w * 8 + z * 4 + h]; }
    };
    auto p_write = [&](int buf) {
#pragma unroll
        for (int i = 0; i < 4; ++i) { const int idx = ct + i * 256, s = idx >> 5, n4 = idx & 31;
            LAS float* d = vec + ((buf * TB + s) * 32 + n4) * 12;
            *(LAS f32x4*)(d) = bf4(pq[i]); *(LAS f32x4*)(d + 4) = bf4(pk[i]); }
        vv[buf * TB * 8 + ct] = bfraw2f(pv);
        if (ct < 64) sc[buf * TB * 2 + ct] = psc;
    };
    auto p_yout = [&](int blk) {
        const int buf = blk & 1; const int s = ct >> 3, r = ct & 7; const int t = tok_seq(z, blk * TB + s);
        const f32x4 y0 = *(const LAS f32x4*)(yo + (buf * TB * 8 + ct) * 8), y1 = *(const LAS f32x4*)(yo + (buf * TB * 8 + ct) * 8 + 4);
        O[(size_t)t * R_LD + r] = f2bf(((y0[0] + y0[1]) + (y0[2] + y0[3])) + ((y1[0] + y1[1]) + (y1[2] + y1[3])));
    };
    const int icol = (ct >> 5) & 7, ks = ct & 31;
    f32x2 S0 = (f32x2){0.f, 0.f}, S1 = S0;
    struct Vx { f32x4 q, k; float v; f32x2 gb; };
    auto c_ld = [&](Vx& x, int buf, int s) {
        const LAS float* d = vec + ((buf * TB + s) * 32 + ks) * 12;
        x.q = *(const LAS f32x4*)(d); x.k = *(const LAS f32x4*)(d + 4);
        x.v = vv[(buf * TB + s) * 8 + icol]; x.gb = *(const LAS f32x2*)(sc + (buf * TB + s) * 2);
    };
    float dd = 0.f;
    auto c_step = [&](const Vx& x, const f32x4& kn, int buf, int s) {
        const float eg = x.gb[0];
        const float cc = x.gb[1] * (x.v - eg * dd);
        const f32x2 eg2 = (f32x2){eg, eg}, cc2 = (f32x2){cc, cc};
        S0 = S0 * eg2 + cc2 * (f32x2){x.k[0], x.k[1]};
        S1 = S1 * eg2 + cc2 * (f32x2){x.k[2], x.k[3]};
        const f32x2 y2 = S0 * (f32x2){x.q[0], x.q[1]} + S1 * (f32x2){x.q[2], x.q[3]};
        const f32x2 d2 = S0 * (f32x2){kn[0], kn[1]} + S1 * (f32x2){kn[2], kn[3]};
        float yp = y2[0] + y2[1], dp = d2[0] + d2[1];
        yp += dpp_<0xB1>(yp); dp += dpp_<0xB1>(dp); yp += dpp_<0x4E>(yp); dp += dpp_<0x4E>(dp);
        dp += dpp_<0x141>(dp); dp += dpp_<0x140>(dp);
        dp = rowpair_sum(dp);
        dd = dp;
        yo[((buf * TB + s) * 8 + icol) * 8 + (ks >> 2)] = yp;
    };
    if (prod) { p_load(0); p_write(0); p_load(1); }
    SCAN_BARRIER();
    for (int b = 0; b < NBLK; ++b) {
        if (prod) {
            if (b + 1 < NBLK) p_write((b + 1) & 1);
            if (b + 2 < NBLK) p_load(b + 2);
            if (b > 0) p_yout(b - 1);
        } else if (cons) {
            const int buf = b & 1;
            Vx xa, xb;
            c_ld(xa, buf, 0);
            { const f32x2 d2 = S0 * (f32x2){xa.k[0], xa.k[1]} + S1 * (f32x2){xa.k[2], xa.k[3]}; dd = rowpair_sum(reduce16(d2[0] + d2[1])); }
#pragma unroll
            for (int s = 0; s < TB; s += 2) {
                c_ld(xb, buf, s + 1); c_step(xa, xb.k, buf, s);
                c_ld(xa, buf, s + 2);
                c_step(xb, xa.k, buf, s + 1);
            }
        }
        SCAN_BARRIER();
    }
    if (prod) p_yout(NBLK - 1);
    SCAN_BARRIER();
}

__device__ __forceinline__ void unpack8(const u32x4 r, float (&f)[8]) {
#pragma unroll
    for (int j = 0; j < 4; ++j) { f[2 * j] = __uint_as_float(r[j] << 16); f[2 * j + 1] = __uint_as_float(r[j] & 0xffff0000u); }
}
__device__ __forceinline__ u32x4 pack8(const float (&f)[8]) { u32x4 o; o[0] = pk2(f[0], f[1]); o[1] = pk2(f[2], f[3]); o[2] = pk2(f[4], f[5]); o[3] = pk2(f[6], f[7]); return o; }
__device__ __forceinline__ void phase_post(const P& p, int l, LAS unsigned char* lds) {
    const bf16_t* PG = (const bf16_t*)(p.ws + OFF_PG); const bf16_t* Rb = (const bf16_t*)(p.ws + OFF_R); const bf16_t* B = (const bf16_t*)(p.ws + OFF_B);
    const bf16_t* RWG = (const bf16_t*)(p.ws + OFF_RWG);
    bf16_t* YC = (bf16_t*)(p.ws + OFF_GDNC);
    const int tid = otid(), wave = tid >> 6, lane = tid & 63, c0 = lane * 8;
    float lnw[8], lnb[8], kac[8], rkc[8], gng[8], dng[8];
#pragma unroll
    for (int j = 0; j < 8; ++j) { lnw[j] = p.in[I_RWLNW][l * 512 + c0 + j]; lnb[j] = p.in[I_RWLNB][l * 512 + c0 + j]; kac[j] = p.in[I_RWKA][l * 512 + c0 + j]; rkc[j] = p.in[I_RWRK][l * 512 + c0 + j];
        gng[j] = p.in[I_GLANG][l * 128 + ((c0 + j) & 127)]; dng[j] = p.in[I_GDNNG][l * 128 + ((c0 + j) & 127)]; }
#pragma unroll 1
    for (int t = blockIdx.x * 8 + wave; t < L; t += gridDim.x * 8) {
        const bf16_t* pgr = PG + (size_t)t * PG_LD; const bf16_t* br = B + (size_t)t * 4096 + c0; const bf16_t* rr = Rb + (size_t)t * R_LD + c0;
        const u32x4 qy0 = *(const u32x4*)(pgr + YRW_COL + c0), qy1 = *(const u32x4*)(pgr + YRW_COL + 512 + c0);
        const u32x4 qr = *(const u32x4*)(br), qk = *(const u32x4*)(br + 512), qv = *(const u32x4*)(br + 1024), qa0 = *(const u32x4*)(br + 2048), qa1 = *(const u32x4*)(br + 2560);
        const u32x4 qg = *(const u32x4*)(RWG + (size_t)t * 512 + c0);
        const u32x4 qo0 = *(const u32x4*)(rr), qo1 = *(const u32x4*)(rr + 512), qd0 = *(const u32x4*)(rr + 1024), qd1 = *(const u32x4*)(rr + 1536);
        const u32x4 qog = *(const u32x4*)(pgr + GLA_OG + c0), qzg = *(const u32x4*)(pgr + GDN_ZG + c0);
        float a[8], b[8], o[8];
        unpack8(qy0, a); unpack8(qy1, b);
        float s = 0.f;
#pragma unroll
        for (int j = 0; j < 8; ++j) { a[j] += b[j]; s += a[j]; }
        const float mean = reduce8(s) * (1.f / 64.f);
        float s2 = 0.f;
#pragma unroll
        for (int j = 0; j < 8; ++j) { a[j] -= mean; s2 += a[j] * a[j]; }
        const float rstd = rsqrtf(reduce8(s2) * (1.f / 64.f) + 64e-5f);
        {
            float r[8], k[8], z0[8], z1[8];
            unpack8(qr, r); unpack8(qk, k); unpack8(qa0, z0); unpack8(qa1, z1);
            float sb = 0.f;
#pragma unroll
            for (int j = 0; j < 8; ++j) sb += r[j] * rkc[j] * (k[j] * (1.f + (z0[j] - 1.f) * kac[j]) + k[j] * (1.f + (z1[j] - 1.f) * kac[j]));
            const float bon = reduce8(sb);
            unpack8(qv, r); unpack8(qg, k);
#pragma unroll
            for (int j = 0; j < 8; ++j) o[j] = (a[j] * rstd * lnw[j] + lnb[j] + bon * r[j]) * k[j];
            *(u32x4*)(YC + (size_t)t * 512 + c0) = pack8(o);
        }
        unpack8(qo0, a); unpack8(qo1, b);
        s = 0.f;
#pragma unroll
        for (int j = 0; j < 8; ++j) { a[j] += b[j]; s += a[j] * a[j]; }
        float rs = rsqrtf(reduce16(s) * (1.f / 128.f) + 1e-6f);
        unpack8(qog, b);
#pragma unroll
        for (int j = 0; j < 8; ++j) o[j] = a[j] * rs * gng[j] * silu_(b[j]);
        *(u32x4*)(YC + (size_t)L * 512 + (size_t)t * 512 + c0) = pack8(o);
        unpack8(qd0, a); unpack8(qd1, b);
        s = 0.f;
#pragma unroll
        for (int j = 0; j < 8; ++j) { a[j] += b[j]; s += a[j] * a[j]; }
        rs = rsqrtf(reduce16(s) * (1.f / 128.f) + 1e-6f);
        unpack8(qzg, b);
#pragma unroll
        for (int j = 0; j < 8; ++j) o[j] = a[j] * rs * dng[j] * silu_(b[j]);
        *(u32x4*)(YC + (size_t)2 * L * 512 + (size_t)t * 512 + c0) = pack8(o);
    }
}

__device__ __forceinline__ void phase_final(const P& p) {
    const float* H = (const float*)(p.ws + OFF_H); const float* gamma = p.in[I_FINALG];
    const int tid_ = otid(); const int wave = tid_ >> 6, lane = tid_ & 63;
    for (int row = blockIdx.x * 8 + wave; row < NLAT; row += gridDim.x * 8) {
        const float* src = H + (size_t)(row + NCTX) * 1024;
        f32x4 v[4]; float ss = 0.f;
#pragma unroll
        for (int j = 0; j < 4; ++j) { v[j] = *(const f32x4*)(src + j * 256 + lane * 4); ss += (v[j][0] * v[j][0] + v[j][1] * v[j][1]) + (v[j][2] * v[j][2] + v[j][3] * v[j][3]); }
        ss = wave_sum(ss);
        const float rstd = rsqrtf(ss * (1.f / 1024.f) + 1e-6f);
#pragma unroll
        for (int j = 0; j < 4; ++j) { const int col = j * 256 + lane * 4; const f32x4 g = *(const f32x4*)(gamma + col);
            *(f32x4*)(p.out + (size_t)row * 1024 + col) = v[j] * rstd * g; }
    }
}


#define XB_TMO      128
#define XB_XCNT(j)  (256  + 64 * (j))
#define XB_XSUB(j)  (1280 + 64 * (j))
#define XB_XGEN(j)  (2304 + 64 * (j))
#define XB_TOP      3328
#define XB_TOPGEN   3392
#define XCD_BAR_WORDS 3456
#define XB_SPIN_CAP (1u << 18)
__device__ __forceinline__ unsigned xb_ld(unsigned* p)              { return __hip_atomic_load(p, __ATOMIC_RELAXED, __HIP_MEMORY_SCOPE_AGENT); }
__device__ __forceinline__ unsigned xb_add(unsigned* p, unsigned v) { return __hip_atomic_fetch_add(p, v, __ATOMIC_RELAXED, __HIP_MEMORY_SCOPE_AGENT); }
__device__ __forceinline__ unsigned xb_xcc_id() { return (unsigned)__builtin_amdgcn_s_getreg((3 << 11) | 20) & 0xFu; }
#define XB_SPIN(cond, bar) do { unsigned _sp = 0; while (cond) { __builtin_amdgcn_s_sleep(1); \
    if ((++_sp & 255u) == 0u) { if (xb_ld(&(bar)[XB_TMO])) break; if (_sp > XB_SPIN_CAP) { atomicAdd(&(bar)[XB_TMO], 1u); break; } } } } while (0)
struct XcdBarrier { unsigned* bar; unsigned x; volatile LAS unsigned* st; };
__device__ __forceinline__ XcdBarrier xcd_barrier_post(unsigned* bar, volatile LAS unsigned* st) {
    XcdBarrier b; b.bar = bar; b.x = xb_xcc_id(); b.st = st;
    if (threadIdx.x == 0) (void)xb_add(&bar[XB_XCNT(b.x)], 1u);
    return b;
}
__device__ __forceinline__ void xcd_barrier_complete(unsigned* bar, unsigned x, unsigned& nloc, unsigned& nx) {
    const unsigned G = gridDim.x * gridDim.y * gridDim.z;
    unsigned sum, cnt, mine, sp = 0u;
    for (;;) {
        sum = 0u; cnt = 0u; mine = 0u;
#pragma unroll
        for (unsigned j = 0; j < 16; ++j) { const unsigned c = xb_ld(&bar[XB_XCNT(j)]); sum += c; cnt += (c > 0u) ? 1u : 0u; mine = (j == x) ? c : mine; }
        if (sum == G) break;
        __builtin_amdgcn_s_sleep(1);
        if ((++sp & 255u) == 0u) { if (xb_ld(&bar[XB_TMO])) break; if (sp > XB_SPIN_CAP) { atomicAdd(&bar[XB_TMO], 1u); break; } }
    }
    nloc = mine > 0u ? mine : 1u; nx = cnt > 0u ? cnt : 1u;
}
__device__ __forceinline__ void xcd_barrier(const XcdBarrier& b) {
    asm volatile("s_waitcnt vmcnt(0)" ::: "memory");
    __syncthreads();
    if (threadIdx.x == 0) {
        unsigned* bar = b.bar;
        __builtin_amdgcn_s_waitcnt(0);
        unsigned nloc = b.st[0], nx = b.st[1];
        if (nloc == 0u) { xcd_barrier_complete(bar, b.x, nloc, nx); b.st[0] = nloc; b.st[1] = nx; }
        const unsigned old = xb_add(&bar[XB_XSUB(b.x)], 1u);
        const unsigned gen = old / nloc;
        if (old + 1u == (gen + 1u) * nloc) {
            __builtin_amdgcn_fence(__ATOMIC_RELEASE, "agent");
            asm volatile("s_waitcnt vmcnt(0)" ::: "memory");
            const unsigned og = xb_add(&bar[XB_TOP], 1u);
            const unsigned tg = og / nx;
            if (og + 1u == (tg + 1u) * nx) xb_add(&bar[XB_TOPGEN], 1u);
            else XB_SPIN(xb_ld(&bar[XB_TOPGEN]) == tg, bar);
            __builtin_amdgcn_fence(__ATOMIC_ACQUIRE, "agent");
            xb_add(&bar[XB_XGEN(b.x)], 1u);
            asm volatile("s_waitcnt vmcnt(0)" ::: "memory");
        } else {
            XB_SPIN(xb_ld(&bar[XB_XGEN(b.x)]) == gen, bar);
            __builtin_amdgcn_fence(__ATOMIC_ACQUIRE, "agent");
            asm volatile("s_waitcnt vmcnt(0)" ::: "memory");
        }
    }
    __syncthreads();
}

__global__ void __launch_bounds__(512, 2) fwd_megakernel(P p) {
    extern __shared__ __attribute__((aligned(16))) unsigned char shm_raw[];
    LAS unsigned char* lds = (LAS unsigned char*)shm_raw;
    cg::grid_group grid = cg::this_grid();
    const int G = gridDim.x, wg = blockIdx.x;
    unsigned char* ws = p.ws;
    float* H = (float*)(ws + OFF_H); bf16_t* HN = (bf16_t*)(ws + OFF_HN); bf16_t* WIN = (bf16_t*)(ws + OFF_WIN);
    const float* MODall = (const float*)(ws + OFF_MOD);

    volatile LAS unsigned* xbst = (volatile LAS unsigned*)(lds + 131072);
    if (threadIdx.x == 0) { xbst[0] = 0u; xbst[1] = 0u; xbst[2] = 0u; xbst[3] = 0u; }
    __syncthreads();
    const XcdBarrier xb = xcd_barrier_post((unsigned*)(ws + OFF_BAR), xbst);
    phase_mod(p, lds);
    grid.sync();
    for (int l = 0; l < DEPTH; ++l) {
        const float* MOD = MODall + (size_t)l * 2 * 6144;
        const bool lastl = (l == DEPTH - 1);
        const int Mg = lastl ? NLAT : L, pm0 = lastl ? 1 : 0;
        if (l == 0) phase_norm<true>(p, l, p.in[I_N1G] + l * 1024, 0, 1); else phase_norm<false>(p, l, p.in[I_N1G] + l * 1024, 0, 1);
        {
            const float* win = p.in[I_WIN] + (size_t)l * 1024 * IN_COLS;
            convert_T(win, IN_COLS, 1024, 0, 1920, WIN, (LAS float*)lds, wg, G);
            convert_T(win, IN_COLS, 1024, 1920, 3632, WIN + (size_t)2048 * 1024, (LAS float*)lds, (wg + 64) % G, G);
            convert_T(win, IN_COLS, 1024, 5552, 3072, WIN + (size_t)NMAIN * 1024, (LAS float*)lds, (wg + 128) % G, G);
            build_wl(p, l, wg, G);
        }
        xcd_barrier(xb);
        {
            pg8::Gemm g{HN, WIN, L, NMAIN, 1024, 16}; pg8::StaticOrder S; S.init(L, NMAIN, G, wg);
            EpiInMain E{(bf16_t*)(ws + OFF_R), (bf16_t*)(ws + OFF_PG)};
            pg8::gemm_phase(lds, g, S, E);
        }
        xcd_barrier(xb);
#ifndef NO_PREP
        phase_prep(p, l, lds);
        xcd_barrier(xb);
        {
            pg8::Gemm g{(const bf16_t*)(ws + OFF_XL), (const bf16_t*)(ws + OFF_WL), L, 2560, 512, 8}; pg8::StaticOrder S; S.init(L, 2560, G, wg);
            EpiLora E{(bf16_t*)(ws + OFF_B), (bf16_t*)(ws + OFF_RWG), p.in[I_RWW0] + (size_t)l * 1024, p.in[I_RWA0] + (size_t)l * 1024};
            pg8::gemm_phase(lds, g, S, E);
        }
#endif
        xcd_barrier(xb);
#ifndef NO_SCAN
        if (wg < 64) scan_rwkv(p, l, wg, lds);
        else if (wg < 96) scan_gla(p, l, wg - 64, lds);
        else if (wg < 224) scan_gdn(p, l, wg - 96, lds);
#endif
        xcd_barrier(xb);
#ifndef NO_POST
        phase_post(p, l, lds);
#endif
        xcd_barrier(xb);
        {
            convert_T(p.in[I_WBR] + (size_t)l * 3 * 512 * 1024, 1024, 512, 0, 1024, (bf16_t*)(ws + OFF_WBR), (LAS float*)lds, wg, G);
            convert_T(p.in[I_WBR] + (size_t)l * 3 * 512 * 1024 + (size_t)512 * 1024, 1024, 512, 0, 1024, (bf16_t*)(ws + OFF_WBR) + (size_t)1024 * 512, (LAS float*)lds, (wg + 128) % G, G);
            convert_T(p.in[I_WBR] + (size_t)l * 3 * 512 * 1024 + (size_t)2 * 512 * 1024, 1024, 512, 0, 1024, (bf16_t*)(ws + OFF_WBR) + (size_t)2 * 1024 * 512, (LAS float*)lds, wg, G);
            convert_T(p.in[I_WOUT] + (size_t)l * 1024 * 1024, 1024, 1024, 0, 1024, (bf16_t*)(ws + OFF_WOUT), (LAS float*)lds, wg, G);
            convert_T(p.in[I_W1] + (size_t)l * 1024 * 4096, 4096, 1024, 0, 4096, (bf16_t*)(ws + OFF_W1), (LAS float*)lds, wg, G);
            convert_T(p.in[I_W2] + (size_t)l * 4096 * 1024, 1024, 4096, 0, 1024, (bf16_t*)(ws + OFF_W2), (LAS float*)lds, wg, G);
            pg8::Gemm g{HN, WIN + (size_t)NMAIN * 1024, L, 3072, 1024, 16}; pg8::StaticOrder S; S.init(Mg, 3072, G, wg, pm0);
            EpiGates E{(bf16_t*)(ws + OFF_B)};
            pg8::gemm_phase(lds, g, S, E);
        }
        xcd_barrier(xb);
        {
            const bf16_t* YC = (const bf16_t*)(ws + OFF_GDNC); const bf16_t* WBR = (const bf16_t*)(ws + OFF_WBR);
            pg8::StaticOrder S; S.init(Mg, 1024, G, wg, pm0);
            { pg8::Gemm g{YC, WBR, L, 1024, 512, 8}; EpiBranch<0> E{(const bf16_t*)(ws + OFF_B), (float*)(ws + OFF_PG), HN}; pg8::gemm_phase(lds, g, S, E); }
            { pg8::Gemm g{YC + (size_t)L * 512, WBR + (size_t)1024 * 512, L, 1024, 512, 8}; EpiBranch<1> E{(const bf16_t*)(ws + OFF_B), (float*)(ws + OFF_PG), HN}; pg8::gemm_phase(lds, g, S, E); }
            { pg8::Gemm g{YC + (size_t)2 * L * 512, WBR + (size_t)2 * 1024 * 512, L, 1024, 512, 8}; EpiBranch<2> E{(const bf16_t*)(ws + OFF_B), (float*)(ws + OFF_PG), HN}; pg8::gemm_phase(lds, g, S, E); }
        }
        xcd_barrier(xb);
        {
            pg8::Gemm g{HN, (const bf16_t*)(ws + OFF_WOUT), L, 1024, 1024, 16}; pg8::StaticOrder S; S.init(Mg, 1024, G, wg, pm0);
            EpiResid E{H, MOD + 2 * 1024, MOD + 6144 + 2 * 1024};
            pg8::gemm_phase(lds, g, S, E);
        }
        xcd_barrier(xb);
        phase_norm<false>(p, l, p.in[I_N2G] + l * 1024, 3, 4);
        xcd_barrier(xb);
        {
            pg8::Gemm g{HN, (const bf16_t*)(ws + OFF_W1), L, 4096, 1024, 16}; pg8::StaticOrder S; S.init(Mg, 4096, G, wg, pm0);
            EpiMlp1 E{(bf16_t*)(ws + OFF_B)};
            pg8::gemm_phase(lds, g, S, E);
        }
        xcd_barrier(xb);
        {
            pg8::Gemm g{(const bf16_t*)(ws + OFF_B), (const bf16_t*)(ws + OFF_W2), L, 1024, 4096, 64}; pg8::StaticOrder S; S.init(Mg, 1024, G, wg, pm0);
            EpiResid E{H, MOD + 5 * 1024, MOD + 6144 + 5 * 1024};
            pg8::gemm_phase(lds, g, S, E);
        }
        xcd_barrier(xb);
    }
    phase_final(p);
}

extern "C" void kernel_launch(void* const* d_in, const int* in_sizes, int n_in, void* d_out, int out_size, void* d_ws, size_t ws_size, hipStream_t stream) {
    static int grid_blocks = 0;
    if (n_in != 32 || ws_size < WS_END || out_size != NLAT * DM) {
        fprintf(stderr, "kernel_launch: unexpected shapes / workspace (n_in %d, ws %zu need %zu, out %d)\n", n_in, ws_size, (size_t)WS_END, out_size);
        hipMemsetAsync(d_out, 0xFF, (size_t)out_size * 4, stream);
        return;
    }
    if (!grid_blocks) {
        int dev = 0, cus = 0, per_cu = 0;
        hipGetDevice(&dev);
        hipDeviceGetAttribute(&cus, hipDeviceAttributeMultiprocessorCount, dev);
        hipFuncSetAttribute((const void*)fwd_megakernel, hipFuncAttributeMaxDynamicSharedMemorySize, LDS_BYTES);
        hipOccupancyMaxActiveBlocksPerMultiprocessor(&per_cu, (const void*)fwd_megakernel, 512, LDS_BYTES);
        if (per_cu < 1) per_cu = 1;
        grid_blocks = cus * 1;
        (void)hipGetLastError();
    }
    P p{};
    for (int i = 0; i < 32; ++i) p.in[i] = (const float*)d_in[i];
    p.out = (float*)d_out; p.ws = (unsigned char*)d_ws;
    (void)hipMemsetAsync((unsigned char*)d_ws + OFF_BAR, 0, 16384, stream);
    void* args[] = {&p};
    hipError_t e = hipLaunchCooperativeKernel((const void*)fwd_megakernel, dim3(grid_blocks), dim3(512), args, LDS_BYTES, stream);
    if (e != hipSuccess) fprintf(stderr, "cooperative launch failed: %s (grid %d)\n", hipGetErrorString(e), grid_blocks);
}
```

Before: 12.00 ms.

## Permute GEMM B rows for contiguous epilogue stores, cheapen transcendentals, hoist scan LDS bases

Staged B-tile rows are permuted so each lane's MFMA output columns become contiguous groups of 8. Epilogues then write adjacent 4-wide chunks instead of 16-strided ones. The branch-merge epilogue now accumulates in a bf16 buffer rather than an fp32 scratch buffer, which cuts memory traffic but adds rounding at each branch. Several transcendentals (softplus/exp chains, tanh, expm1) are replaced with algebraically equivalent sigmoid/exp forms, and the scan consumers hoist per-block LDS base pointers out of the inner loops.

```diff
diff --git a/kernel.hip b/kernel.hip
--- a/kernel.hip
+++ b/kernel.hip
@@ -70,6 +70,7 @@
 namespace pg8 {
 constexpr int BM = 256, BK = 64, HALF = 128, HTB = HALF * BK * 2, STAGE_BYTES = 8 * HTB, NXCD = 8, WGM = 8;
 __host__ __device__ __forceinline__ int lds_byte(int r, int c) { const int st = (r >> 4) * 2 + (c >> 5), rr = r & 15, cc = c & 31, ob = rr * 64 + cc * 2; return st * 1024 + (ob ^ (((ob >> 9) & 1) << 5)); }
+__host__ __device__ __forceinline__ int perm32(int rho) { const int n = rho >> 4, i = rho & 15; return 8 * (i >> 2) + 4 * n + (i & 3); }
 __host__ __device__ __forceinline__ void stage_rc(int b, int& R, int& C) { const int st = b / 1024, sb = b % 1024, swz = sb ^ (((sb >> 9) & 1) << 5); R = (st >> 1) * 16 + swz / 64; C = (st & 1) * 32 + (swz % 64) / 2; }
 struct Unit { int pm, pn, k0; };
 struct Gemm { const bf16_t* A; const bf16_t* Bt; int M, N, K, nt; };
@@ -98,9 +99,10 @@
 #endif
     const int tid = otid(), wid = __builtin_amdgcn_readfirstlane(tid >> 6), lane = tid & 63, wr = wid >> 2, wc = wid & 3, fr = lane & 15, fq = lane >> 4;
     const int K = g.K, nt = g.nt;
-    unsigned voffA[2];
-#pragma unroll
-    for (int i = 0; i < 2; ++i) { int R, C; stage_rc(tid * 16 + i * 8192, R, C); voffA[i] = (unsigned)(R * K + C) * 2u; }
+    unsigned voffA[2], voffB[2];
+#pragma unroll
+    for (int i = 0; i < 2; ++i) { int R, C; stage_rc(tid * 16 + i * 8192, R, C); const int Rb = (R & ~31) + perm32(R & 31);
+        voffA[i] = (unsigned)(R * K + C) * 2u; voffB[i] = (unsigned)(Rb * K + C) * 2u; }
     const size_t kstep = (size_t)(BK * 2);
     const size_t hstep = (size_t)HALF * K * 2;
     const size_t tstep = 2 * hstep;
@@ -132,10 +134,10 @@
     bf16x8 At[4][2], B0[2][2], B1[2][2];
     const size_t kstep0 = (size_t)(BK * 2);
     const char* cA = (const char*)g.A + (size_t)cur.pm * tstep + (size_t)cur.k0 * kstep0; const char* cB = (const char*)g.Bt + (size_t)cur.pn * tstep + (size_t)cur.k0 * kstep0;
-    PG8_STAGE(PG8_SB(0, 0), cB, voffA); PG8_STAGE(PG8_SA(0, 0), cA, voffA); PG8_STAGE(PG8_SB(0, 1), cB + hstep, voffA); PG8_STAGE(PG8_SA(0, 1), cA + hstep, voffA);
+    PG8_STAGE(PG8_SB(0, 0), cB, voffB); PG8_STAGE(PG8_SA(0, 0), cA, voffA); PG8_STAGE(PG8_SB(0, 1), cB + hstep, voffB); PG8_STAGE(PG8_SA(0, 1), cA + hstep, voffA);
     if (wr == 1) PG8_BAR;
     PG8_WAIT_V(4); PG8_BAR;
-    PG8_STAGE(PG8_SB(1, 0), cB + kstep, voffA); PG8_STAGE(PG8_SA(1, 0), cA + kstep, voffA); PG8_STAGE(PG8_SB(1, 1), cB + hstep + kstep, voffA);
+    PG8_STAGE(PG8_SB(1, 0), cB + kstep, voffB); PG8_STAGE(PG8_SA(1, 0), cA + kstep, voffA); PG8_STAGE(PG8_SB(1, 1), cB + hstep + kstep, voffB);
     PG8_WAIT_V(6); PG8_BAR;
     for (;;) {
         const bool has_next = S.next(ui + 1, nxt);
@@ -147,19 +149,19 @@
             const char* a3 = a2 + kstep; const char* b3 = b2 + kstep;
             PG8_LDB(B0, 0, 0); PG8_SCHED; PG8_LDA(At, 0, 0); PG8_STAGE(PG8_SA(1, 1), a1 + hstep, voffA);
             PG8_WAIT_L(8); PG8_BAR; PG8_WAIT_L(0); PG8_MMA(0, 0, At, B0); PG8_BAR; PG8_SCHED;
-            PG8_LDB(B1, 0, 1); PG8_STAGE(PG8_SB(0, 0), b2, voffA);
+            PG8_LDB(B1, 0, 1); PG8_STAGE(PG8_SB(0, 0), b2, voffB);
             PG8_BAR; PG8_WAIT_L(0); PG8_MMA(0, 1, At, B1); PG8_BAR;
             PG8_LDA(At, 0, 1); PG8_STAGE(PG8_SA(0, 0), a2, voffA);
             PG8_BAR; PG8_WAIT_L(0); PG8_MMA(1, 0, At, B0); PG8_BAR; PG8_SCHED;
-            PG8_STAGE(PG8_SB(0, 1), b2 + hstep, voffA);
+            PG8_STAGE(PG8_SB(0, 1), b2 + hstep, voffB);
             PG8_WAIT_V(6); PG8_BAR; PG8_MMA(1, 1, At, B1); PG8_BAR;
             PG8_LDB(B0, 1, 0); PG8_SCHED; PG8_LDA(At, 1, 0); PG8_STAGE(PG8_SA(0, 1), a2 + hstep, voffA);
             PG8_WAIT_L(8); PG8_BAR; PG8_WAIT_L(0); PG8_MMA(0, 0, At, B0); PG8_BAR; PG8_SCHED;
-            PG8_LDB(B1, 1, 1); PG8_STAGE(PG8_SB(1, 0), b3, voffA);
+            PG8_LDB(B1, 1, 1); PG8_STAGE(PG8_SB(1, 0), b3, voffB);
             PG8_BAR; PG8_WAIT_L(0); PG8_MMA(0, 1, At, B1); PG8_BAR;
             PG8_LDA(At, 1, 1); PG8_STAGE(PG8_SA(1, 0), a3, voffA);
             PG8_BAR; PG8_WAIT_L(0); PG8_MMA(1, 0, At, B0); PG8_BAR; PG8_SCHED;
-            PG8_STAGE(PG8_SB(1, 1), b3 + hstep, voffA);
+            PG8_STAGE(PG8_SB(1, 1), b3 + hstep, voffB);
             PG8_WAIT_V(6); PG8_BAR; PG8_MMA(1, 1, At, B1); PG8_BAR;
         }
         E(acc, cur, wr, wc, fr, fq);
@@ -198,61 +200,61 @@
     __device__ __forceinline__ void operator()(const f32x4 (&acc)[2][2][4][2], const Unit& u, int wr, int wc, int fr, int fq) const {
         bf16_t* dst; int ld, c0;
         if (u.pn < 8) { dst = R; ld = R_LD; c0 = u.pn * 256; } else { dst = PG; ld = PG_LD; c0 = (u.pn - 8) * 256; }
-        const int row0 = u.pm * 256 + wr * 64 + fr, col0 = c0 + wc * 32 + 4 * fq;
+        const int row0 = u.pm * 256 + wr * 64 + fr, col0 = c0 + wc * 32 + 8 * fq;
 #pragma unroll
         EPI_LOOP_ROWS { bf16_t* rowp = dst + (size_t)(row0 + ai * 128 + m * 16) * ld + col0;
 #pragma unroll
-            EPI_LOOP_COLS { const f32x4 v = acc[ai][bj][m][n]; *(u32x2*)(rowp + bj * 128 + n * 16) = (u32x2){pk2(v[0], v[1]), pk2(v[2], v[3])}; } }
+            EPI_LOOP_COLS { const f32x4 v = acc[ai][bj][m][n]; *(u32x2*)(rowp + bj * 128 + n * 4) = (u32x2){pk2(v[0], v[1]), pk2(v[2], v[3])}; } }
     }
 };
 struct EpiGates {
     bf16_t* G;
     __device__ __forceinline__ void operator()(const f32x4 (&acc)[2][2][4][2], const Unit& u, int wr, int wc, int fr, int fq) const {
-        const int row0 = u.pm * 256 + wr * 64 + fr, col0 = u.pn * 256 + wc * 32 + 4 * fq;
+        const int row0 = u.pm * 256 + wr * 64 + fr, col0 = u.pn * 256 + wc * 32 + 8 * fq;
 #pragma unroll
         EPI_LOOP_ROWS { bf16_t* rowp = G + (size_t)(row0 + ai * 128 + m * 16) * 3072 + col0;
 #pragma unroll
             EPI_LOOP_COLS { const f32x4 v = acc[ai][bj][m][n];
-                *(u32x2*)(rowp + bj * 128 + n * 16) = (u32x2){pk2(sigmoid_(v[0]), sigmoid_(v[1])), pk2(sigmoid_(v[2]), sigmoid_(v[3]))}; } }
+                *(u32x2*)(rowp + bj * 128 + n * 4) = (u32x2){pk2(sigmoid_(v[0]), sigmoid_(v[1])), pk2(sigmoid_(v[2]), sigmoid_(v[3]))}; } }
     }
 };
 template <int GI> struct EpiBranch {
     const bf16_t* G; float* MG; bf16_t* MB;
     __device__ __forceinline__ void operator()(const f32x4 (&acc)[2][2][4][2], const Unit& u, int wr, int wc, int fr, int fq) const {
-        const int row0 = u.pm * 256 + wr * 64 + fr, col0 = u.pn * 256 + wc * 32 + 4 * fq;
+        const int row0 = u.pm * 256 + wr * 64 + fr, col0 = u.pn * 256 + wc * 32 + 8 * fq;
 #pragma unroll
         EPI_LOOP_ROWS { const size_t row = (size_t)(row0 + ai * 128 + m * 16);
 #pragma unroll
-            EPI_LOOP_COLS { const int col = col0 + bj * 128 + n * 16; const f32x4 v = acc[ai][bj][m][n];
+            EPI_LOOP_COLS { const int col = col0 + bj * 128 + n * 4; const f32x4 v = acc[ai][bj][m][n];
                 const u32x2 gq = *(const u32x2*)(G + row * 3072 + GI * 1024 + col);
                 f32x4 gv = (f32x4){__uint_as_float(gq[0] << 16), __uint_as_float(gq[0] & 0xffff0000u), __uint_as_float(gq[1] << 16), __uint_as_float(gq[1] & 0xffff0000u)};
                 f32x4 r = v * gv;
-                if (GI > 0) r += *(const f32x4*)(MG + row * 1024 + col);
-                if (GI < 2) *(f32x4*)(MG + row * 1024 + col) = r;
-                else *(u32x2*)(MB + row * 1024 + col) = (u32x2){pk2(r[0], r[1]), pk2(r[2], r[3])}; } }
+                if (GI > 0) { const u32x2 mq = *(const u32x2*)(MB + row * 1024 + col);
+                    r += (f32x4){__uint_as_float(mq[0] << 16), __uint_as_float(mq[0] & 0xffff0000u), __uint_as_float(mq[1] << 16), __uint_as_float(mq[1] & 0xffff0000u)}; }
+                *(u32x2*)(MB + row * 1024 + col) = (u32x2){pk2(r[0], r[1]), pk2(r[2], r[3])}; } }
     }
 };
 struct EpiResid {
     float* H; const float* gate_lat; const float* gate_ctx;
     __device__ __forceinline__ void operator()(const f32x4 (&acc)[2][2][4][2], const Unit& u, int wr, int wc, int fr, int fq) const {
-        const int row0 = u.pm * 256 + wr * 64 + fr, col0 = u.pn * 256 + wc * 32 + 4 * fq;
+        const int row0 = u.pm * 256 + wr * 64 + fr, col0 = u.pn * 256 + wc * 32 + 8 * fq;
         const float* gp = (u.pm == 0) ? gate_ctx : gate_lat;
         f32x4 gv[2][2];
 #pragma unroll
-        EPI_LOOP_COLS gv[bj][n] = *(const f32x4*)(gp + col0 + bj * 128 + n * 16);
+        EPI_LOOP_COLS gv[bj][n] = *(const f32x4*)(gp + col0 + bj * 128 + n * 4);
 #pragma unroll
         EPI_LOOP_ROWS { float* rowp = H + (size_t)(row0 + ai * 128 + m * 16) * 1024 + col0;
 #pragma unroll
-            EPI_LOOP_COLS { f32x4* q = (f32x4*)(rowp + bj * 128 + n * 16); *q = *q + acc[ai][bj][m][n] * gv[bj][n]; } }
+            EPI_LOOP_COLS { f32x4* q = (f32x4*)(rowp + bj * 128 + n * 4); *q = *q + acc[ai][bj][m][n] * gv[bj][n]; } }
     }
 };
 struct EpiLora {
     bf16_t* B; bf16_t* RWG; const float* w0; const float* a0;
     __device__ __forceinline__ void operator()(const f32x4 (&acc)[2][2][4][2], const Unit& u, int wr, int wc, int fr, int fq) const {
-        const int row0 = u.pm * 256 + wr * 64 + fr, blk = u.pn >> 1, cbase = (u.pn & 1) * 256 + wc * 32 + 4 * fq;
+        const int row0 = u.pm * 256 + wr * 64 + fr, blk = u.pn >> 1, cbase = (u.pn & 1) * 256 + wc * 32 + 8 * fq;
         f32x4 bv[2][2];
 #pragma unroll
-        EPI_LOOP_COLS { const int cc = cbase + bj * 128 + n * 16;
+        EPI_LOOP_COLS { const int cc = cbase + bj * 128 + n * 4;
             bv[bj][n] = blk < 2 ? *(const f32x4*)(w0 + blk * 512 + cc) : (blk < 4 ? *(const f32x4*)(a0 + (blk - 2) * 512 + cc) : (f32x4){0.f, 0.f, 0.f, 0.f}); }
         bf16_t* dst; int ld;
         if (blk < 2) { dst = B + 3072 + blk * 512; ld = 4096; } else if (blk < 4) { dst = B + 2048 + (blk - 2) * 512; ld = 4096; } else { dst = RWG; ld = 512; }
@@ -262,23 +264,23 @@
             EPI_LOOP_COLS { f32x4 v = acc[ai][bj][m][n] + bv[bj][n];
                 if (blk < 2) {
 #pragma unroll
-                    for (int j = 0; j < 4; ++j) { const float x = -v[j]; const float sp = fmaxf(x, 0.f) + __logf(1.f + __expf(-fabsf(x))); v[j] = 1.f - __expf(-__expf(-sp - 0.5f)); }
+                    for (int j = 0; j < 4; ++j) v[j] = 1.f - __expf(-0.60653066f * sigmoid_(v[j]));
                 } else if (blk < 4) {
 #pragma unroll
                     for (int j = 0; j < 4; ++j) v[j] = sigmoid_(v[j]);
                 }
-                *(u32x2*)(rowp + bj * 128 + n * 16) = (u32x2){pk2(v[0], v[1]), pk2(v[2], v[3])}; } }
+                *(u32x2*)(rowp + bj * 128 + n * 4) = (u32x2){pk2(v[0], v[1]), pk2(v[2], v[3])}; } }
     }
 };
 struct EpiResidAtomic {
     float* H; const float* gate_ctx;
     __device__ __forceinline__ void operator()(const f32x4 (&acc)[2][2][4][2], const Unit& u, int wr, int wc, int fr, int fq) const {
-        const int row0 = u.pm * 256 + wr * 64 + fr, col0 = u.pn * 256 + wc * 32 + 4 * fq;
+        const int row0 = u.pm * 256 + wr * 64 + fr, col0 = u.pn * 256 + wc * 32 + 8 * fq;
         const float* gp = gate_ctx + col0;
 #pragma unroll
         EPI_LOOP_ROWS { float* rowp = H + (size_t)(row0 + ai * 128 + m * 16) * 1024 + col0;
 #pragma unroll
-            EPI_LOOP_COLS { const f32x4 v = acc[ai][bj][m][n] * *(const f32x4*)(gp + bj * 128 + n * 16); float* q = rowp + bj * 128 + n * 16;
+            EPI_LOOP_COLS { const f32x4 v = acc[ai][bj][m][n] * *(const f32x4*)(gp + bj * 128 + n * 4); float* q = rowp + bj * 128 + n * 4;
                 unsafeAtomicAdd(q, v[0]); unsafeAtomicAdd(q + 1, v[1]); unsafeAtomicAdd(q + 2, v[2]); unsafeAtomicAdd(q + 3, v[3]); }
             asm volatile("" ::: "memory"); }
     }
@@ -286,14 +288,14 @@
 struct EpiMlp1 {
     bf16_t* U;
     __device__ __forceinline__ void operator()(const f32x4 (&acc)[2][2][4][2], const Unit& u, int wr, int wc, int fr, int fq) const {
-        const int row0 = u.pm * 256 + wr * 64 + fr, col0 = u.pn * 256 + wc * 32 + 4 * fq;
+        const int row0 = u.pm * 256 + wr * 64 + fr, col0 = u.pn * 256 + wc * 32 + 8 * fq;
 #pragma unroll
         EPI_LOOP_ROWS { bf16_t* rowp = U + (size_t)(row0 + ai * 128 + m * 16) * 4096 + col0;
 #pragma unroll
             EPI_LOOP_COLS { f32x4 v = acc[ai][bj][m][n];
 #pragma unroll
                 for (int j = 0; j < 4; ++j) { const float t = fmaxf(v[j], 0.f); v[j] = t * t; }
-                *(u32x2*)(rowp + bj * 128 + n * 16) = (u32x2){pk2(v[0], v[1]), pk2(v[2], v[3])}; } }
+                *(u32x2*)(rowp + bj * 128 + n * 4) = (u32x2){pk2(v[0], v[1]), pk2(v[2], v[3])}; } }
     }
 };
 
@@ -403,7 +405,7 @@
                 const float k = mk0 * hp * xk[tt] + (1.f - mk0 - mk1) * xk[tt + 1] + mk1 * hn * xk[tt + 2];
                 const float v = mv0 * hp * xv[tt] + (1.f - mv0 - mv1) * xv[tt + 1] + mv1 * hn * xv[tt + 2];
                 float e = me0 * hp * xe[tt] + (1.f - me0 - me1) * xe[tt + 1] + me1 * hn * xe[tt + 2];
-                if (c < 128) e = tanhf(e); else if (c >= 256 && c < 384) e = sigmoid_(e); else if (c >= 384) e = 0.f;
+                if (c < 128) e = 2.f * sigmoid_(2.f * e) - 1.f; else if (c >= 256 && c < 384) e = sigmoid_(e); else if (c >= 384) e = 0.f;
                 const float kr = k * kkc;
                 const float ssq = wave_sum(kr * kr);
                 bf16_t* bp = B + (size_t)t * 4096 + c;
@@ -422,8 +424,8 @@
             float zv = gabv;
 #pragma unroll
             for (int e = 0; e < 16; ++e) zv += gal[tt * 32 + gz * 16 + e] * ga2v[e];
-            const float la = -softplus_(-zv) * (1.f / 16.f);
-            GLAD[(size_t)(t0 + tt) * 512 + tid] = f2bf(-expm1f(la));
+            const float la = __logf(sigmoid_(zv)) * (1.f / 16.f);
+            GLAD[(size_t)(t0 + tt) * 512 + tid] = f2bf(1.f - __expf(la));
         }
         }
         {
@@ -551,12 +553,13 @@
             Y[(size_t)t * PG_LD + r] = f2bf(((y0[0] + y0[1]) + (y0[2] + y0[3])) + ((y1[0] + y1[1]) + (y1[2] + y1[3]))); }
     };
     const int irow = (ct >> 4) & 15, ks = ct & 15;
+    const LAS float* vbase = vec; const LAS float* vvb = vv; LAS float* yob = yo;
     f32x2 S0 = (f32x2){0.f, 0.f}, S1 = S0;
     struct Vx { f32x4 kk, w, b, k, r; float v; };
     auto c_ld = [&](Vx& x, int buf, int s) {
-        const LAS float* d = vec + ((buf * TB + s) * 16 + ks) * 20;
+        const LAS float* d = vbase + s * 320;
         x.kk = *(const LAS f32x4*)(d); x.w = *(const LAS f32x4*)(d + 4); x.b = *(const LAS f32x4*)(d + 8); x.k = *(const LAS f32x4*)(d + 12);
-        x.r = *(const LAS f32x4*)(d + 16); x.v = vv[(buf * TB + s) * 16 + irow];
+        x.r = *(const LAS f32x4*)(d + 16); x.v = vvb[s * 16];
     };
     float sa = 0.f;
     auto c_step = [&](const Vx& x, const f32x4& kkn, int buf, int s) {
@@ -569,7 +572,7 @@
         yp += dpp_<0xB1>(yp); sp += dpp_<0xB1>(sp); sp += dpp_<0x4E>(sp);
         sp += dpp_<0x141>(sp); sp += dpp_<0x140>(sp);
         sa = sp;
-        yo[((buf * TB + s) * 16 + irow) * 8 + (ks >> 1)] = yp;
+        yob[s * 128] = yp;
     };
     if (prod) { p_load(0); p_write(0); p_load(1); }
     SCAN_BARRIER();
@@ -580,6 +583,7 @@
             if (b > 0) p_yout(b - 1);
         } else if (cons) {
             const int buf = b & 1;
+            vbase = vec + (buf * TB * 16 + ks) * 20; vvb = vv + buf * TB * 16 + irow; yob = yo + (buf * TB * 16 + irow) * 8 + (ks >> 1);
             Vx xa, xb;
             c_ld(xa, buf, 0);
             { const f32x2 s2 = S0 * (f32x2){xa.kk[0], xa.kk[1]} + S1 * (f32x2){xa.kk[2], xa.kk[3]}; sa = reduce16(s2[0] + s2[1]); }
@@ -630,14 +634,15 @@
             O[(size_t)t * R_LD + r] = f2bf((y0[0] + y0[1]) + (y0[2] + y0[3])); }
     };
     const int icol = (ct >> 3) & 31, ks = ct & 7;
+    const LAS float* vbase = vec; const LAS float* vvb = vv; LAS float* yob = yo;
     f32x2 S[4];
 #pragma unroll
     for (int j = 0; j < 4; ++j) S[j] = (f32x2){0.f, 0.f};
     struct Vx { f32x4 q0, q1, k0, k1, a0, a1; float v; };
     auto c_ld = [&](Vx& x, int buf, int s) {
-        const LAS float* d = vec + ((buf * TB + s) * 8 + ks) * 24;
+        const LAS float* d = vbase + s * 192;
         x.q0 = *(const LAS f32x4*)(d); x.q1 = *(const LAS f32x4*)(d + 4); x.k0 = *(const LAS f32x4*)(d + 8); x.k1 = *(const LAS f32x4*)(d + 12);
-        x.a0 = *(const LAS f32x4*)(d + 16); x.a1 = *(const LAS f32x4*)(d + 20); x.v = vv[(buf * TB + s) * 32 + icol];
+        x.a0 = *(const LAS f32x4*)(d + 16); x.a1 = *(const LAS f32x4*)(d + 20); x.v = vvb[s * 32];
     };
     auto c_upd = [&](const Vx& x) -> float {
         const f32x2 vv2 = (f32x2){x.v, x.v};
@@ -657,6 +662,7 @@
             if (b > 0) p_yout(b - 1);
         } else if (cons) {
             const int buf = b & 1;
+            vbase = vec + (buf * TB * 8 + ks) * 24; vvb = vv + buf * TB * 32 + icol; yob = yo + (buf * TB * 32 + icol) * 4 + (ks >> 1);
             Vx xa, xb;
             c_ld(xa, buf, 0);
 #pragma unroll
@@ -666,7 +672,7 @@
                 c_ld(xa, buf, s + 2);
                 float yb = c_upd(xb);
                 ya += dpp_<0xB1>(ya); yb += dpp_<0xB1>(yb);
-                yo[((buf * TB + s) * 32 + icol) * 4 + (ks >> 1)] = ya; yo[((buf * TB + s + 1) * 32 + icol) * 4 + (ks >> 1)] = yb;
+                yob[s * 128] = ya; yob[(s + 1) * 128] = yb;
             }
         }
         SCAN_BARRIER();
@@ -707,12 +713,13 @@
         O[(size_t)t * R_LD + r] = f2bf(((y0[0] + y0[1]) + (y0[2] + y0[3])) + ((y1[0] + y1[1]) + (y1[2] + y1[3])));
     };
     const int icol = (ct >> 5) & 7, ks = ct & 31;
+    const LAS float* vbase = vec; const LAS float* vvb = vv; const LAS float* scb = sc; LAS float* yob = yo;
     f32x2 S0 = (f32x2){0.f, 0.f}, S1 = S0;
     struct Vx { f32x4 q, k; float v; f32x2 gb; };
     auto c_ld = [&](Vx& x, int buf, int s) {
-        const LAS float* d = vec + ((buf * TB + s) * 32 + ks) * 12;
+        const LAS float* d = vbase + s * 384;
         x.q = *(const LAS f32x4*)(d); x.k = *(const LAS f32x4*)(d + 4);
-        x.v = vv[(buf * TB + s) * 8 + icol]; x.gb = *(const LAS f32x2*)(sc + (buf * TB + s) * 2);
+        x.v = vvb[s * 8]; x.gb = *(const LAS f32x2*)(scb + s * 2);
     };
     float dd = 0.f;
     auto c_step = [&](const Vx& x, const f32x4& kn, int buf, int s) {
@@ -728,7 +735,7 @@
         dp += dpp_<0x141>(dp); dp += dpp_<0x140>(dp);
         dp = rowpair_sum(dp);
         dd = dp;
-        yo[((buf * TB + s) * 8 + icol) * 8 + (ks >> 2)] = yp;
+        yob[s * 64] = yp;
     };
     if (prod) { p_load(0); p_write(0); p_load(1); }
     SCAN_BARRIER();
@@ -739,6 +746,7 @@
             if (b > 0) p_yout(b - 1);
         } else if (cons) {
             const int buf = b & 1;
+            vbase = vec + (buf * TB * 32 + ks) * 12; vvb = vv + buf * TB * 8 + icol; scb = sc + buf * TB * 2; yob = yo + (buf * TB * 8 + icol) * 8 + (ks >> 2);
             Vx xa, xb;
             c_ld(xa, buf, 0);
             { const f32x2 d2 = S0 * (f32x2){xa.k[0], xa.k[1]} + S1 * (f32x2){xa.k[2], xa.k[3]}; dd = rowpair_sum(reduce16(d2[0] + d2[1])); }
```

Result: faster. 11.23 ms (-6.4%).
